# Performance work log

Measured on AMD Instinct MI355X. Metric: run time of the kernel, lower is better.

## Reference

```python
"""Hybrid streaming-encoder trunk: DEPTH post-norm (DeepNorm) layers, each with
parallel head groups (Hymba-style) mixing differential attention (ALiBi), a short
gated convolution and multi-head latent attention (decoupled rotary key), followed
by a gated MLP with a causal depthwise convolution (ConvFFN).
All mixers are chunk-causal with CHUNK = 64.

Inputs:  x (BATCH, SEQ, D_MODEL) float32, positions (BATCH, SEQ) int32, plus weights.
Output:  (BATCH, SEQ, D_MODEL) float32.
"""
import math
import jax, jax.numpy as jnp
from jax import lax

D_MODEL = 2048
BATCH = 1
SEQ = 16384
DEPTH = 2

CHUNK = 64
QBLK = 128
D_MIX = D_MODEL

A_HEADS = 6
A_DHALF = 64
A_DV = 2 * A_DHALF
A_WIDTH = A_HEADS * A_DV

B_WIDTH = 512
CONV_W = 3

C_HEADS = 6
C_NOPE = 64
C_ROPE = 32
C_DV = 128
C_WIDTH = C_HEADS * C_DV
C_Q_RANK = 512
C_KV_RANK = 256
ROPE_THETA = 10000.0

D_FF = 5632

ALPHA = (2.0 * DEPTH) ** 0.25
BETA = (8.0 * DEPTH) ** -0.25

LN_EPS = 1e-5
RMS_EPS = 1e-6
NEG = -1e30

IN_SPLITS = (768, 1536, 2304, 2816, 3328, 3840, 4352, 4608)
P_IN = 4640


def layer_norm(x, g, b):
    xf = x.astype(jnp.float32)
    mu = xf.mean(-1, keepdims=True)
    var = jnp.square(xf - mu).mean(-1, keepdims=True)
    return ((xf - mu) * lax.rsqrt(var + LN_EPS) * g.astype(jnp.float32) + b.astype(jnp.float32)).astype(x.dtype)


def rms_norm(x, g):
    xf = x.astype(jnp.float32)
    r = lax.rsqrt(jnp.mean(jnp.square(xf), -1, keepdims=True) + RMS_EPS)
    return (xf * r * g.astype(jnp.float32)).astype(x.dtype)


def causal_dwconv3(x, w):
    s = x.shape[1]
    xp = jnp.pad(x, ((0, 0), (CONV_W - 1, 0), (0, 0)))
    return sum(w[i] * xp[:, i:i + s] for i in range(CONV_W))


def rope(x, pos):
    d = x.shape[-1]
    inv_freq = ROPE_THETA ** (-jnp.arange(0, d, 2, dtype=jnp.float32) / d)
    ang = pos.astype(jnp.float32)[..., None] * inv_freq
    cos = jnp.cos(ang)[:, :, None, :]
    sin = jnp.sin(ang)[:, :, None, :]
    xf = x.astype(jnp.float32)
    x1, x2 = xf[..., : d // 2], xf[..., d // 2:]
    return jnp.concatenate([x1 * cos - x2 * sin, x1 * sin + x2 * cos], -1).astype(x.dtype)


def chunk_mask(q_idx, s):
    return (q_idx[:, None] // CHUNK) >= (jnp.arange(s)[None, :] // CHUNK)


def to_qblocks(a):
    b, h, s = a.shape[:3]
    return jnp.moveaxis(a.reshape((b, h, s // QBLK, QBLK) + a.shape[3:]), 2, 0)


def from_qblocks(a):
    nq, b, h, q, d = a.shape
    return jnp.moveaxis(a, 0, 2).reshape(b, h, nq * q, d)


def diff_attention(q, k, v, lam, pos, slopes):
    b, h, s = q.shape[:3]
    nq = s // QBLK
    scale = A_DHALF ** -0.5
    k1, k2 = k[..., 0, :], k[..., 1, :]
    pos_k = pos[:, None, None, :]
    qb = to_qblocks(q)
    pos_q = jnp.moveaxis(pos.reshape(b, nq, QBLK), 1, 0)
    idx_q = jnp.arange(s).reshape(nq, QBLK)

    def one(blk):
        qblk, pq, iq = blk
        dist = jnp.abs(pq[:, None, :, None] - pos_k).astype(jnp.float32)
        bias = -slopes[None, :, None, None] * dist
        mask = chunk_mask(iq, s)

        def probs(qh, kh):
            sc = jnp.einsum('bhqd,bhkd->bhqk', qh, kh).astype(jnp.float32) * scale + bias
            return jax.nn.softmax(jnp.where(mask, sc, NEG), axis=-1)

        p = probs(qblk[..., 0, :], k1) - lam * probs(qblk[..., 1, :], k2)
        return jnp.einsum('bhqk,bhkd->bhqd', p.astype(v.dtype), v)

    return from_qblocks(lax.map(one, (qb, pos_q, idx_q)))


def mla_attention(q, k, v):
    b, h, s = q.shape[:3]
    nq = s // QBLK
    scale = (C_NOPE + C_ROPE) ** -0.5
    qb = to_qblocks(q)
    idx_q = jnp.arange(s).reshape(nq, QBLK)

    def one(blk):
        qblk, iq = blk
        sc = jnp.einsum('bhqd,bhkd->bhqk', qblk, k).astype(jnp.float32) * scale
        p = jax.nn.softmax(jnp.where(chunk_mask(iq, s), sc, NEG), axis=-1)
        return jnp.einsum('bhqk,bhkd->bhqd', p.astype(v.dtype), v)

    return from_qblocks(lax.map(one, (qb, idx_q)))


def mixer(h, pos, lam_init, w_in, diff_lambda, diff_norm_g, conv_w,
          mla_q_norm_g, mla_kv_norm_g, w_uq, w_ukv, w_o):
    b, s, _ = h.shape
    proj = h @ w_in
    a_q, a_k, a_v, b_h, b_b, b_c, c_q, c_kv, c_kr = jnp.split(proj, IN_SPLITS, axis=-1)

    q = a_q.reshape(b, s, A_HEADS, 2, A_DHALF).transpose(0, 2, 1, 3, 4)
    k = a_k.reshape(b, s, A_HEADS, 2, A_DHALF).transpose(0, 2, 1, 3, 4)
    v = a_v.reshape(b, s, A_HEADS, A_DV).transpose(0, 2, 1, 3)
    lf = diff_lambda.astype(jnp.float32)
    lam = jnp.exp(jnp.sum(lf[0] * lf[1])) - jnp.exp(jnp.sum(lf[2] * lf[3])) + lam_init
    slopes = 2.0 ** (-8.0 * (jnp.arange(A_HEADS, dtype=jnp.float32) + 1.0) / A_HEADS)
    o_a = diff_attention(q, k, v, lam, pos, slopes)
    o_a = rms_norm(o_a, diff_norm_g) * (1.0 - lam_init)
    o_a = o_a.transpose(0, 2, 1, 3).reshape(b, s, A_WIDTH)

    o_b = b_b * causal_dwconv3(b_c * b_h, conv_w)

    cq = rms_norm(c_q, mla_q_norm_g)
    qc = (cq @ w_uq).reshape(b, s, C_HEADS, C_NOPE + C_ROPE)
    q_nope, q_pe = qc[..., :C_NOPE], rope(qc[..., C_NOPE:], pos)
    ckv = rms_norm(c_kv, mla_kv_norm_g)
    kv = (ckv @ w_ukv).reshape(b, s, C_HEADS, C_NOPE + C_DV)
    k_nope, v_c = kv[..., :C_NOPE], kv[..., C_NOPE:]
    k_pe = jnp.broadcast_to(rope(c_kr[:, :, None, :], pos), (b, s, C_HEADS, C_ROPE))
    qm = jnp.concatenate([q_nope, q_pe], -1).transpose(0, 2, 1, 3)
    km = jnp.concatenate([k_nope, k_pe], -1).transpose(0, 2, 1, 3)
    o_c = mla_attention(qm, km, v_c.transpose(0, 2, 1, 3))
    o_c = o_c.transpose(0, 2, 1, 3).reshape(b, s, C_WIDTH)

    return jnp.concatenate([o_a, o_b, o_c], -1) @ w_o


def conv_ffn(h, w_gate, w_up, conv_w, w_down):
    g = causal_dwconv3(h @ w_gate, conv_w)
    return (jax.nn.silu(g) * (h @ w_up)) @ w_down


def setup_inputs(seed: int = 0) -> dict:
    key = jax.random.key(seed)
    ks = jax.random.split(key, 24)
    n = jax.random.normal
    f32 = jnp.float32
    L = DEPTH
    x = n(ks[0], (BATCH, SEQ, D_MODEL), f32)
    offset = jax.random.randint(ks[1], (BATCH, 1), 0, 64, dtype=jnp.int32) * CHUNK
    positions = (offset + jnp.arange(SEQ, dtype=jnp.int32)[None, :]).astype(jnp.int32)
    return {
        "x": x,
        "positions": positions,
        "ln_in_g": 1.0 + 0.02 * n(ks[2], (D_MODEL,), f32),
        "ln_in_b": 0.02 * n(ks[3], (D_MODEL,), f32),
        "w_in": n(ks[4], (L, D_MODEL, P_IN), f32) * D_MODEL ** -0.5,
        "diff_lambda": 0.1 * n(ks[5], (L, 4, A_DHALF), f32),
        "diff_norm_g": 1.0 + 0.02 * n(ks[6], (L, A_DV), f32),
        "conv_w": n(ks[7], (L, CONV_W, B_WIDTH), f32) * CONV_W ** -0.5,
        "mla_q_norm_g": 1.0 + 0.02 * n(ks[8], (L, C_Q_RANK), f32),
        "mla_kv_norm_g": 1.0 + 0.02 * n(ks[9], (L, C_KV_RANK), f32),
        "w_uq": n(ks[10], (L, C_Q_RANK, C_HEADS * (C_NOPE + C_ROPE)), f32) * C_Q_RANK ** -0.5,
        "w_ukv": n(ks[11], (L, C_KV_RANK, C_HEADS * (C_NOPE + C_DV)), f32) * C_KV_RANK ** -0.5,
        "w_o": n(ks[12], (L, D_MIX, D_MODEL), f32) * (D_MIX ** -0.5 * BETA),
        "ln1_g": 1.0 + 0.02 * n(ks[13], (L, D_MODEL), f32),
        "ln1_b": 0.02 * n(ks[14], (L, D_MODEL), f32),
        "ffn_w_gate": n(ks[15], (L, D_MODEL, D_FF), f32) * D_MODEL ** -0.5,
        "ffn_w_up": n(ks[16], (L, D_MODEL, D_FF), f32) * D_MODEL ** -0.5,
        "ffn_conv_w": n(ks[17], (L, CONV_W, D_FF), f32) * CONV_W ** -0.5,
        "ffn_w_down": n(ks[18], (L, D_FF, D_MODEL), f32) * (D_FF ** -0.5 * BETA),
        "ln2_g": 1.0 + 0.02 * n(ks[19], (L, D_MODEL), f32),
        "ln2_b": 0.02 * n(ks[20], (L, D_MODEL), f32),
    }


def reference(x, positions, ln_in_g, ln_in_b, w_in, diff_lambda, diff_norm_g, conv_w,
              mla_q_norm_g, mla_kv_norm_g, w_uq, w_ukv, w_o, ln1_g, ln1_b,
              ffn_w_gate, ffn_w_up, ffn_conv_w, ffn_w_down, ln2_g, ln2_b):
    h = layer_norm(x, ln_in_g, ln_in_b)
    for l in range(DEPTH):
        lam_init = 0.8 - 0.6 * math.exp(-0.3 * l)
        m = mixer(h, positions, lam_init, w_in[l], diff_lambda[l], diff_norm_g[l], conv_w[l],
                  mla_q_norm_g[l], mla_kv_norm_g[l], w_uq[l], w_ukv[l], w_o[l])
        h = layer_norm(ALPHA * h + m, ln1_g[l], ln1_b[l])
        f = conv_ffn(h, ffn_w_gate[l], ffn_w_up[l], ffn_conv_w[l], ffn_w_down[l])
        h = layer_norm(ALPHA * h + f, ln2_g[l], ln2_b[l])
    return h
```

## Files before the change

### kernel.hip

```cpp
#include <hip/hip_runtime.h>
#include <hip/hip_cooperative_groups.h>
#include <cstdio>
#include <cstdint>
namespace cg = cooperative_groups;

constexpr int S = 16384, DM = 2048, NLAYER = 2, PIN = 4640, PINP = 4864, DFF = 5632;
constexpr int CQR = 512, CKVR = 256, NUQ = 576, NUQP = 768, NUKV = 1152, NUKVP = 1280;
constexpr float LN_EPS = 1e-5f, RMS_EPS = 1e-6f;
constexpr float ALPHA_DN = 1.4142135623730951f;
constexpr float LOG2E = 1.4426950408889634f;
constexpr float QSCALE_A = 0.125f * LOG2E;
constexpr float QSCALE_C = 0.10206207261596577f * LOG2E;
__device__ __forceinline__ int lane_id_v() { int l; asm volatile("v_mbcnt_lo_u32_b32 %0, -1, 0\n\tv_mbcnt_hi_u32_b32 %0, -1, %0" : "=v"(l)); return l; }
namespace pg8 {
#define PG8_LAS __attribute__((address_space(3)))
typedef unsigned short bf16_t;
typedef short bf16x8 __attribute__((ext_vector_type(8)));
typedef float f32x4 __attribute__((ext_vector_type(4)));
typedef unsigned u32x4 __attribute__((ext_vector_type(4)));
constexpr int BM = 256, BK = 64, HALF = 128, HTB = HALF * BK * 2  , STAGE_BYTES = 8 * HTB, NXCD = 8, WGM = 8;

__host__ __device__ __forceinline__ int lds_byte(int r, int c) { const int st = (r >> 4) * 2 + (c >> 5), rr = r & 15, cc = c & 31, ob = rr * 64 + cc * 2; return st * 1024 + (ob ^ (((ob >> 9) & 1) << 5)); }
__host__ __device__ __forceinline__ void stage_rc(int b, int& R, int& C) { const int st = b / 1024, sb = b % 1024, swz = sb ^ (((sb >> 9) & 1) << 5); R = (st >> 1) * 16 + swz / 64; C = (st & 1) * 32 + (swz % 64) / 2; }
__host__ __device__ __forceinline__ int perm32(int rho) { const int n = rho >> 4, i = rho & 15; return 8 * (i >> 2) + 4 * n + (i & 3); }

struct Unit { int pm, pn; };
struct Gemm { const bf16_t* A; const bf16_t* Bt; int M, N, K; };

struct StaticOrder {
    int nM, nN, nwg, G, c;
    __host__ __device__ void init(int M, int N, int G_, int c_) { nM = M / BM; nN = N / BM; nwg = nM * nN; G = G_; c = c_; }
    __host__ __device__ bool next(int i, Unit& u) const {
        const long L = (long)i * G + c; if (L >= nwg) return false;
        int wgid = (int)L; { const int q = nwg / NXCD, r = nwg % NXCD, xcd = wgid % NXCD, off = wgid / NXCD; wgid = (xcd < r ? xcd * (q + 1) : r * (q + 1) + (xcd - r) * q) + off; }
        const int nig = WGM * nN, gid = wgid / nig, fm = gid * WGM, gsz = (nM - fm) < WGM ? (nM - fm) : WGM;
        u.pm = fm + ((wgid % nig) % gsz); u.pn = (wgid % nig) / gsz; return true;
    }
    __device__ __forceinline__ void a_ready(const Unit&) const {}
    __device__ __forceinline__ void done(const Unit&) const {}
};

__device__ __forceinline__ unsigned cvt_pk_bf16(float lo, float hi) { unsigned r; asm volatile("v_cvt_pk_bf16_f32 %0, %1, %2" : "=v"(r) : "v"(lo), "v"(hi)); return r; }
typedef float f32x2 __attribute__((ext_vector_type(2)));
template <class Epi, class Sched, bool ALIGN_EPI = false, bool SP2 = false>
__device__ __forceinline__ void gemm_phase(PG8_LAS unsigned char* lds, const Gemm g, const Sched& S, const Epi& E) {
    int tid_ = threadIdx.x; asm volatile("" : "+v"(tid_));
    const int tid = tid_, wid = __builtin_amdgcn_readfirstlane(tid >> 6), lane = tid & 63, wr = wid >> 2, wc = wid & 3, fr = lane & 15, fq = lane >> 4;
    const int K = g.K, nt = K / BK;
    unsigned voffA[2], voffB[2];
#pragma unroll
    for (int i = 0; i < 2; ++i) { int R, C; stage_rc(tid * 16 + i * 8192, R, C); const int Rb = Epi::PERM ? ((R & ~31) + perm32(R & 31)) : R;
        voffA[i] = (unsigned)(R * K + C) * 2u; voffB[i] = (unsigned)(Rb * K + C) * 2u; }
    const size_t kstep = (size_t)(BK * 2);
    const size_t hstep = (size_t)HALF * K * 2;
    const size_t tstep = 2 * hstep;
    const unsigned ldsw = (unsigned)wid * 1024u;
    const int aoff = lds_byte(wr * 64 + fr, fq * 8), boff = lds_byte(wc * 32 + fr, fq * 8);
#define PG8_SA(b, h) (((b) * 2 + (h)) * HTB)
#define PG8_SB(b, h) ((4 + (b) * 2 + (h)) * HTB)
#define PG8_STAGE(bufoff, gbase, voff) do { _Pragma("unroll") for (int _i = 0; _i < 2; ++_i) \
        __builtin_amdgcn_global_load_lds((const unsigned*)((const char*)(gbase) + (voff)[_i]), (PG8_LAS unsigned*)(lds + (bufoff) + ldsw + _i * 8192), 16, 0, 0); } while (0)
#define PG8_LDA(dst, b, h) do { _Pragma("unroll") for (int m = 0; m < 4; ++m) _Pragma("unroll") for (int k = 0; k < 2; ++k) dst[m][k] = *(const PG8_LAS bf16x8*)(lds + PG8_SA(b, h) + aoff + m * 2048 + k * 1024); } while (0)
#define PG8_LDB(dst, b, h) do { _Pragma("unroll") for (int n = 0; n < 2; ++n) _Pragma("unroll") for (int k = 0; k < 2; ++k) dst[n][k] = *(const PG8_LAS bf16x8*)(lds + PG8_SB(b, h) + boff + n * 2048 + k * 1024); } while (0)
#define PG8_MMA(ai, bj, At, Bt) do { __builtin_amdgcn_s_setprio(1); _Pragma("unroll") for (int m = 0; m < 4; ++m) _Pragma("unroll") for (int n = 0; n < 2; ++n) _Pragma("unroll") for (int k = 0; k < 2; ++k) \
        acc[ai][bj][m][n] = __builtin_amdgcn_mfma_f32_16x16x32_bf16(Bt[n][k], At[m][k], acc[ai][bj][m][n], 0, 0, 0); __builtin_amdgcn_s_setprio(0); } while (0)
#define PG8_WAIT_V(n) asm volatile("s_waitcnt vmcnt(" #n ")" ::: "memory")
#define PG8_WAIT_L(n) asm volatile("s_waitcnt lgkmcnt(" #n ")" ::: "memory")
#define PG8_BAR __builtin_amdgcn_s_barrier()
#define PG8_SCHED __builtin_amdgcn_sched_barrier(0)
    Unit cur, nxt; int ui = 0;
    if (!S.next(0, cur)) return;
    f32x4 acc[2][2][4][2];
#pragma unroll
    for (int a = 0; a < 2; ++a)
#pragma unroll
        for (int b = 0; b < 2; ++b)
#pragma unroll
            for (int m = 0; m < 4; ++m)
#pragma unroll
                for (int n = 0; n < 2; ++n) acc[a][b][m][n] = (f32x4){0.f, 0.f, 0.f, 0.f};
    bf16x8 At[4][2], B0[2][2], B1[2][2];
    const char* cA = (const char*)g.A + (size_t)cur.pm * tstep; const char* cB = (const char*)g.Bt + (size_t)cur.pn * tstep;
    S.a_ready(cur);
    if constexpr (SP2) {
        PG8_STAGE(PG8_SB(0, 0), cB, voffB); PG8_STAGE(PG8_SB(0, 1), cB + hstep, voffB); PG8_STAGE(PG8_SA(0, 0), cA, voffA); PG8_STAGE(PG8_SA(0, 1), cA + hstep, voffA);
        if (wr == 1) PG8_BAR;
        PG8_WAIT_V(2); PG8_BAR;
        PG8_STAGE(PG8_SB(1, 0), cB + kstep, voffB); PG8_STAGE(PG8_SA(1, 0), cA + kstep, voffA); PG8_STAGE(PG8_SB(1, 1), cB + hstep + kstep, voffB);
        PG8_WAIT_V(6); PG8_BAR;
    } else {
        PG8_STAGE(PG8_SB(0, 0), cB, voffB); PG8_STAGE(PG8_SA(0, 0), cA, voffA); PG8_STAGE(PG8_SB(0, 1), cB + hstep, voffB); PG8_STAGE(PG8_SA(0, 1), cA + hstep, voffA);
        if (wr == 1) PG8_BAR;
        PG8_WAIT_V(4); PG8_BAR;
        PG8_STAGE(PG8_SB(1, 0), cB + kstep, voffB); PG8_STAGE(PG8_SA(1, 0), cA + kstep, voffA); PG8_STAGE(PG8_SB(1, 1), cB + hstep + kstep, voffB);
        PG8_WAIT_V(6); PG8_BAR;
    }
    for (;;) {
        const bool has_next = S.next(ui + 1, nxt);
        const char* nA = has_next ? (const char*)g.A + (size_t)nxt.pm * tstep : cA; const char* nB = has_next ? (const char*)g.Bt + (size_t)nxt.pn * tstep : cB;
        for (int t = 0; t < nt; t += 2) {
            const bool last = (t == nt - 2);
            const char* a1 = cA + (size_t)(t + 1) * kstep;
            const char* a2 = last ? nA : cA + (size_t)(t + 2) * kstep; const char* b2 = last ? nB : cB + (size_t)(t + 2) * kstep;
            const char* a3 = a2 + kstep; const char* b3 = b2 + kstep;
            if (last && has_next) S.a_ready(nxt);
            if constexpr (SP2) {
            PG8_LDB(B0, 0, 0); PG8_LDB(B1, 0, 1); PG8_SCHED; PG8_LDA(At, 0, 0); PG8_STAGE(PG8_SA(1, 1), a1 + hstep, voffA);
            PG8_WAIT_V(8); PG8_WAIT_L(0); PG8_BAR; PG8_MMA(0, 0, At, B0); PG8_MMA(0, 1, At, B1); PG8_BAR; PG8_SCHED;
            PG8_LDA(At, 0, 1); PG8_STAGE(PG8_SB(0, 0), b2, voffB); PG8_STAGE(PG8_SB(0, 1), b2 + hstep, voffB); PG8_STAGE(PG8_SA(0, 0), a2, voffA);
            PG8_WAIT_V(8); PG8_WAIT_L(0); PG8_BAR; PG8_MMA(1, 0, At, B0); PG8_MMA(1, 1, At, B1); PG8_BAR; PG8_SCHED;
            PG8_LDB(B0, 1, 0); PG8_LDB(B1, 1, 1); PG8_SCHED; PG8_LDA(At, 1, 0); PG8_STAGE(PG8_SA(0, 1), a2 + hstep, voffA);
            PG8_WAIT_V(8); PG8_WAIT_L(0); PG8_BAR; PG8_MMA(0, 0, At, B0); PG8_MMA(0, 1, At, B1); PG8_BAR; PG8_SCHED;
            PG8_LDA(At, 1, 1); PG8_STAGE(PG8_SB(1, 0), b3, voffB); PG8_STAGE(PG8_SB(1, 1), b3 + hstep, voffB); PG8_STAGE(PG8_SA(1, 0), a3, voffA);
            PG8_WAIT_V(8); PG8_WAIT_L(0); PG8_BAR; PG8_MMA(1, 0, At, B0); PG8_MMA(1, 1, At, B1); PG8_BAR; PG8_SCHED;
            } else {
            PG8_LDB(B0, 0, 0); PG8_SCHED; PG8_LDA(At, 0, 0); PG8_STAGE(PG8_SA(1, 1), a1 + hstep, voffA);
            PG8_WAIT_L(8); PG8_BAR; PG8_WAIT_L(0); PG8_MMA(0, 0, At, B0); PG8_BAR; PG8_SCHED;
            PG8_LDB(B1, 0, 1); PG8_STAGE(PG8_SB(0, 0), b2, voffB);
            PG8_BAR; PG8_WAIT_L(0); PG8_MMA(0, 1, At, B1); PG8_BAR;
            PG8_LDA(At, 0, 1); PG8_STAGE(PG8_SA(0, 0), a2, voffA);
            PG8_BAR; PG8_WAIT_L(0); PG8_MMA(1, 0, At, B0); PG8_BAR; PG8_SCHED;
            PG8_STAGE(PG8_SB(0, 1), b2 + hstep, voffB);
            PG8_WAIT_V(6); PG8_BAR; PG8_MMA(1, 1, At, B1); PG8_BAR;
            PG8_LDB(B0, 1, 0); PG8_SCHED; PG8_LDA(At, 1, 0); PG8_STAGE(PG8_SA(0, 1), a2 + hstep, voffA);
            PG8_WAIT_L(8); PG8_BAR; PG8_WAIT_L(0); PG8_MMA(0, 0, At, B0); PG8_BAR; PG8_SCHED;
            PG8_LDB(B1, 1, 1); PG8_STAGE(PG8_SB(1, 0), b3, voffB);
            PG8_BAR; PG8_WAIT_L(0); PG8_MMA(0, 1, At, B1); PG8_BAR;
            PG8_LDA(At, 1, 1); PG8_STAGE(PG8_SA(1, 0), a3, voffA);
            PG8_BAR; PG8_WAIT_L(0); PG8_MMA(1, 0, At, B0); PG8_BAR; PG8_SCHED;
            PG8_STAGE(PG8_SB(1, 1), b3 + hstep, voffB);
            PG8_WAIT_V(6); PG8_BAR; PG8_MMA(1, 1, At, B1); PG8_BAR;
            }
        }
        if constexpr (ALIGN_EPI) { if (wr == 0) PG8_BAR; }
        if constexpr (!Epi::AFTER_DRAIN) { E(acc, cur, wr, wc, fr, fq); S.done(cur); }
        if (!has_next) break;
#pragma unroll
        for (int a = 0; a < 2; ++a)
#pragma unroll
            for (int b = 0; b < 2; ++b)
#pragma unroll
                for (int m = 0; m < 4; ++m)
#pragma unroll
                    for (int n = 0; n < 2; ++n) acc[a][b][m][n] = (f32x4){0.f, 0.f, 0.f, 0.f};
        cur = nxt; cA = nA; cB = nB; ++ui;
        if constexpr (ALIGN_EPI) { if (wr == 1) PG8_BAR; }
    }
    PG8_WAIT_V(0);
    if constexpr (!ALIGN_EPI) { if (wr == 0) PG8_BAR; }
    PG8_BAR;
    if constexpr (Epi::AFTER_DRAIN) { E.fused(acc, cur, wr, wc, fr, fq, lds, wid, lane); S.done(cur); }
#undef PG8_SA
#undef PG8_SB
#undef PG8_STAGE
#undef PG8_LDA
#undef PG8_LDB
#undef PG8_MMA
#undef PG8_WAIT_V
#undef PG8_WAIT_L
#undef PG8_BAR
#undef PG8_SCHED
}
}

namespace pg8 {
__device__ __forceinline__ u32x4 pack8(const f32x4 a, const f32x4 b, float sc) {
    u32x4 w; w.x = cvt_pk_bf16(a[0] * sc, a[1] * sc); w.y = cvt_pk_bf16(a[2] * sc, a[3] * sc); w.z = cvt_pk_bf16(b[0] * sc, b[1] * sc); w.w = cvt_pk_bf16(b[2] * sc, b[3] * sc); return w;
}
struct EpiProj {
    static constexpr bool PERM = true, AFTER_DRAIN = false;
    bf16_t *Aq, *Ak, *Av, *Bh, *Bb, *Bc, *cq, *ckv, *ckr; float* ssq;
    __device__ __forceinline__ void operator()(const f32x4 (&acc)[2][2][4][2], const Unit& u, int wr, int wc, int fr_, int fq_) const {
        const int ln_ = lane_id_v(), fr = ln_ & 15, fq = ln_ >> 4; (void)fr_; (void)fq_;
        const int pn = u.pn; bf16_t* base; int ldc, colt, ssqi = -1, valid = 256; float sc = 1.f;
        if (pn < 3) { base = Aq; ldc = 768; colt = pn * 256; sc = QSCALE_A; }
        else if (pn < 6) { base = Ak; ldc = 768; colt = (pn - 3) * 256; }
        else if (pn < 9) { base = Av; ldc = 768; colt = (pn - 6) * 256; }
        else if (pn < 11) { base = Bh; ldc = 512; colt = (pn - 9) * 256; }
        else if (pn < 13) { base = Bb; ldc = 512; colt = (pn - 11) * 256; }
        else if (pn < 15) { base = Bc; ldc = 512; colt = (pn - 13) * 256; }
        else if (pn < 17) { base = cq; ldc = 512; colt = (pn - 15) * 256; ssqi = (pn - 15) * 4 + wc; }
        else if (pn < 18) { base = ckv; ldc = 256; colt = 0; ssqi = 8 + wc; }
        else { base = ckr; ldc = 32; colt = 0; valid = 32; }
        const int row0 = u.pm * BM + wr * 64 + fr, cl = wc * 32 + 8 * fq;
#pragma unroll
        for (int ai = 0; ai < 2; ++ai)
#pragma unroll
            for (int m = 0; m < 4; ++m) {
                const int row = row0 + ai * HALF + m * 16; bf16_t* rowp = base + (size_t)row * ldc + colt + cl;
                float q = 0.f;
#pragma unroll
                for (int bj = 0; bj < 2; ++bj) {
                    const f32x4 v0 = acc[ai][bj][m][0], v1 = acc[ai][bj][m][1];
                    q += (v0[0] * v0[0] + v0[1] * v0[1]) + (v0[2] * v0[2] + v0[3] * v0[3]) + (v1[0] * v1[0] + v1[1] * v1[1]) + (v1[2] * v1[2] + v1[3] * v1[3]);
                    if (cl + bj * HALF < valid) *(u32x4*)(rowp + bj * HALF) = pack8(v0, v1, sc);
                }
                if (ssqi >= 0) { q += __shfl_xor(q, 16); q += __shfl_xor(q, 32); if (fq == 0) ssq[(size_t)row * 12 + ssqi] = q; }
            }
    }
};
struct EpiQm {
    static constexpr bool PERM = true, AFTER_DRAIN = false;
    bf16_t* qm; const float* ssq; const float* cost; const float* sint;
    __device__ __forceinline__ void operator()(const f32x4 (&acc)[2][2][4][2], const Unit& u, int wr, int wc, int fr_, int fq_) const {
        const int ln_ = lane_id_v(), fr = ln_ & 15, fq = ln_ >> 4; (void)fr_; (void)fq_;
        const int row0 = u.pm * BM + wr * 64 + fr;
#pragma unroll
        for (int ai = 0; ai < 2; ++ai)
#pragma unroll
            for (int m = 0; m < 4; ++m) {
                const int row = row0 + ai * HALF + m * 16;
                const f32x4 s0 = *(const f32x4*)(ssq + (size_t)row * 12), s1 = *(const f32x4*)(ssq + (size_t)row * 12 + 4);
                const float rq = 1.0f / sqrtf((((s0[0] + s0[1]) + (s0[2] + s0[3])) + ((s1[0] + s1[1]) + (s1[2] + s1[3]))) * (1.0f / CQR) + RMS_EPS);
#pragma unroll
                for (int bj = 0; bj < 2; ++bj) {
                    const int g32 = u.pn * 8 + bj * 4 + wc;
                    if (g32 >= NUQ / 32) continue;
                    f32x4 v0 = acc[ai][bj][m][0] * rq, v1 = acc[ai][bj][m][1] * rq;
                    if (g32 % 3 == 2) {
                        f32x4 p0, p1;
#pragma unroll
                        for (int i = 0; i < 4; ++i) { p0[i] = __shfl_xor(v0[i], 32); p1[i] = __shfl_xor(v1[i], 32); }
                        const int j0 = (fq & 1) * 8;
                        const f32x4 c0 = *(const f32x4*)(cost + (size_t)row * 16 + j0), c1 = *(const f32x4*)(cost + (size_t)row * 16 + j0 + 4);
                        f32x4 n0 = *(const f32x4*)(sint + (size_t)row * 16 + j0), n1 = *(const f32x4*)(sint + (size_t)row * 16 + j0 + 4);
                        if (fq < 2) { n0 = -n0; n1 = -n1; }
                        v0 = v0 * c0 + p0 * n0; v1 = v1 * c1 + p1 * n1;
                    }
                    *(u32x4*)(qm + (size_t)row * NUQ + g32 * 32 + 8 * fq) = pack8(v0, v1, QSCALE_C);
                }
            }
    }
};
struct EpiKv {
    static constexpr bool PERM = true, AFTER_DRAIN = false;
    bf16_t* km; bf16_t* vc; const float* ssq;
    __device__ __forceinline__ void operator()(const f32x4 (&acc)[2][2][4][2], const Unit& u, int wr, int wc, int fr_, int fq_) const {
        const int ln_ = lane_id_v(), fr = ln_ & 15, fq = ln_ >> 4; (void)fr_; (void)fq_;
        const int row0 = u.pm * BM + wr * 64 + fr;
#pragma unroll
        for (int ai = 0; ai < 2; ++ai)
#pragma unroll
            for (int m = 0; m < 4; ++m) {
                const int row = row0 + ai * HALF + m * 16;
                const f32x4 s0 = *(const f32x4*)(ssq + (size_t)row * 12 + 8);
                const float rk = 1.0f / sqrtf(((s0[0] + s0[1]) + (s0[2] + s0[3])) * (1.0f / CKVR) + RMS_EPS);
#pragma unroll
                for (int bj = 0; bj < 2; ++bj) {
                    const int c8 = u.pn * 256 + bj * HALF + wc * 32 + 8 * fq;
                    if (c8 >= NUKV) continue;
                    bf16_t* dst = (c8 < 384) ? km + (size_t)row * NUQ + (c8 >> 6) * 96 + (c8 & 63) : vc + (size_t)row * 768 + (c8 - 384);
                    *(u32x4*)dst = pack8(acc[ai][bj][m][0], acc[ai][bj][m][1], rk);
                }
            }
    }
};
struct EpiResid {
    static constexpr bool PERM = false, AFTER_DRAIN = false;
    float* h;
    __device__ __forceinline__ void operator()(const f32x4 (&acc)[2][2][4][2], const Unit& u, int wr, int wc, int fr_, int fq_) const {
        const int ln_ = lane_id_v(), fr = ln_ & 15, fq = ln_ >> 4; (void)fr_; (void)fq_;
        const int row0 = u.pm * BM + wr * 64 + fr, col0 = u.pn * BM + wc * 32 + 4 * fq;
#pragma unroll
        for (int ai = 0; ai < 2; ++ai)
#pragma unroll
            for (int m = 0; m < 4; ++m) {
                float* rowp = h + (size_t)(row0 + ai * HALF + m * 16) * DM + col0;
                f32x4 t[2][2];
#pragma unroll
                for (int bj = 0; bj < 2; ++bj)
#pragma unroll
                    for (int n = 0; n < 2; ++n) t[bj][n] = *(const f32x4*)(rowp + bj * HALF + n * 16);
#pragma unroll
                for (int bj = 0; bj < 2; ++bj)
#pragma unroll
                    for (int n = 0; n < 2; ++n) *(f32x4*)(rowp + bj * HALF + n * 16) = t[bj][n] * ALPHA_DN + acc[ai][bj][m][n];
                asm volatile("" ::: "memory");
            }
    }
};
struct EpiGateUp {
    static constexpr bool PERM = true, AFTER_DRAIN = false;
    bf16_t* a; const float* cw; float* GS; float* US;
    __device__ __forceinline__ void operator()(const f32x4 (&acc)[2][2][4][2], const Unit& u, int wr, int wc, int fr_, int fq_) const {
        const int ln_ = lane_id_v(), fr = ln_ & 15, fq = ln_ >> 4; (void)fr_; (void)fq_;
        const int ch0 = u.pn * 128 + wc * 32 + 8 * fq, lane = fq * 16 + fr;
        const int src1 = (lane & 48) | ((fr - 1) & 15), src2 = (lane & 48) | ((fr - 2) & 15);
        f32x4 w0[2], w1[2], w2[2];
#pragma unroll
        for (int n = 0; n < 2; ++n) { w0[n] = *(const f32x4*)(cw + ch0 + 4 * n); w1[n] = *(const f32x4*)(cw + DFF + ch0 + 4 * n); w2[n] = *(const f32x4*)(cw + 2 * DFF + ch0 + 4 * n); }
#pragma unroll
        for (int ai = 0; ai < 2; ++ai) {
            const int span = u.pm * 4 + ai * 2 + wr;
            f32x4 q1[2] = {(f32x4){0.f, 0.f, 0.f, 0.f}, (f32x4){0.f, 0.f, 0.f, 0.f}}, q2[2] = {(f32x4){0.f, 0.f, 0.f, 0.f}, (f32x4){0.f, 0.f, 0.f, 0.f}};
#pragma unroll
            for (int m = 0; m < 4; ++m) {
                f32x4 o[2];
#pragma unroll
                for (int n = 0; n < 2; ++n) {
                    const f32x4 g = acc[ai][0][m][n], up = acc[ai][1][m][n]; f32x4 s1, s2;
#pragma unroll
                    for (int i = 0; i < 4; ++i) { s1[i] = __shfl(g[i], src1); s2[i] = __shfl(g[i], src2); }
                    f32x4 p1, p2;
#pragma unroll
                    for (int i = 0; i < 4; ++i) { p1[i] = fr >= 1 ? s1[i] : q1[n][i]; p2[i] = fr >= 2 ? s2[i] : q2[n][i]; }
                    q1[n] = s1; q2[n] = s2;
                    const f32x4 cv = w0[n] * p2 + w1[n] * p1 + w2[n] * g;
#pragma unroll
                    for (int i = 0; i < 4; ++i) o[n][i] = cv[i] * up[i] * __builtin_amdgcn_rcpf(1.0f + __builtin_amdgcn_exp2f(-LOG2E * cv[i]));
                    if (m == 0 && fr < 2) { *(f32x4*)(GS + ((size_t)span * 4 + fr) * DFF + ch0 + 4 * n) = g; *(f32x4*)(US + ((size_t)span * 2 + fr) * DFF + ch0 + 4 * n) = up; }
                    if (m == 3 && fr >= 14) *(f32x4*)(GS + ((size_t)span * 4 + fr - 12) * DFF + ch0 + 4 * n) = g;
                }
                const int row = u.pm * BM + ai * HALF + wr * 64 + m * 16 + fr;
                *(u32x4*)(a + (size_t)row * DFF + ch0) = pack8(o[0], o[1], 1.0f);
            }
        }
    }
};
}

namespace att {
typedef unsigned short bf16_t;
typedef short bf16x8 __attribute__((ext_vector_type(8)));
typedef short s16x4 __attribute__((ext_vector_type(4)));
typedef float f32x16 __attribute__((ext_vector_type(16)));
typedef float f32x4 __attribute__((ext_vector_type(4)));
typedef unsigned u32x4 __attribute__((ext_vector_type(4)));
#define SBAR() __builtin_amdgcn_sched_barrier(0)
#define ALAS __attribute__((address_space(3)))
constexpr int SHM_V = 64 * 128 * 2, SHM_KMAX = 64 * (96 * 2 + 16);
constexpr int L_V = 0, L_K = 2 * SHM_V, L_POS = L_K + 2 * SHM_KMAX, L_WS = L_POS + 2 * 64 * 4, L_END = L_WS + 8 * 64 * 4;
constexpr float THR = 8.f;
__device__ __forceinline__ int v_st(int k, int c) { const int kk = (k & ~0xC) | ((k & 4) << 1) | ((k & 8) >> 1); return ((kk >> 3) * 4 + (c >> 5)) * 512 + ((kk & 7) * 32 + (c & 31)) * 2; }
__device__ __forceinline__ int v_rd_base(int lane) { return ((lane & 3) << 3) | (((lane >> 2) & 3) << 6) | (((lane >> 4) & 1) << 5) | (((lane >> 5) & 1) << 8); }
constexpr int v_rd_off(int d0, int ks, int half) { return d0 * 512 + ks * 4096 + half * 2048; }
__device__ __forceinline__ int crow(int r, int hi) { return (r & 3) + 8 * (r >> 2) + 4 * hi; }
__device__ __forceinline__ unsigned cvtpk(float lo, float hi) { unsigned r; asm volatile("v_cvt_pk_bf16_f32 %0, %1, %2" : "=v"(r) : "v"(lo), "v"(hi)); return r; }

__device__ __forceinline__ void partialSM(f32x16& p0, f32x16& p1, float& m_reg, float& alpha) {
    float pmax = p0[0];
#pragma unroll
    for (int r = 1; r < 16; ++r) pmax = fmaxf(pmax, p0[r]);
#pragma unroll
    for (int r = 0; r < 16; ++r) pmax = fmaxf(pmax, p1[r]);
    { auto rr = __builtin_amdgcn_permlane32_swap(__float_as_uint(pmax), __float_as_uint(pmax), false, false);
      pmax = fmaxf(__uint_as_float(rr[0]), __uint_as_float(rr[1])); }
    float mn;
    if (__builtin_expect(__all((pmax - m_reg) <= THR), 1)) { mn = m_reg; alpha = 1.f; }
    else { mn = fmaxf(m_reg, pmax); alpha = __builtin_amdgcn_exp2f(m_reg - mn); m_reg = mn; }
#pragma unroll
    for (int r = 0; r < 16; ++r) { p0[r] -= mn; p1[r] -= mn; }
#pragma unroll
    for (int r = 0; r < 16; ++r) p0[r] = __builtin_amdgcn_exp2f(p0[r]);
}
__device__ __forceinline__ void finishSM(f32x16& p0, f32x16& p1, float alpha, float& l_reg, bf16x8& pa0, bf16x8& pa1, bf16x8& pa2, bf16x8& pa3) {
#pragma unroll
    for (int r = 0; r < 16; ++r) p1[r] = __builtin_amdgcn_exp2f(p1[r]);
    float ps = 0;
#pragma unroll
    for (int r = 0; r < 16; ++r) ps += p0[r];
#pragma unroll
    for (int r = 0; r < 16; ++r) ps += p1[r];
    { auto rr = __builtin_amdgcn_permlane32_swap(__float_as_uint(ps), __float_as_uint(ps), false, false);
      ps = __uint_as_float(rr[0]) + __uint_as_float(rr[1]); }
    l_reg = l_reg * alpha + ps;
#define PK4(P, B_, OUT) do { unsigned a0 = cvtpk(P[B_+0], P[B_+1]), a1 = cvtpk(P[B_+2], P[B_+3]);                          \
        unsigned b0 = cvtpk(P[B_+4], P[B_+5]), b1 = cvtpk(P[B_+6], P[B_+7]);                                             \
        auto r0 = __builtin_amdgcn_permlane32_swap(a0, b0, false, false); auto r1 = __builtin_amdgcn_permlane32_swap(a1, b1, false, false); \
        u32x4 w = {r0[0], r1[0], r0[1], r1[1]}; OUT = *reinterpret_cast<bf16x8*>(&w); } while (0)
    PK4(p0, 0, pa0); PK4(p0, 8, pa1); PK4(p1, 0, pa2); PK4(p1, 8, pa3);
#undef PK4
}
template <int DQK, bool ALIBI>
__device__ __forceinline__ void qkt(f32x16& p0, f32x16& p1, const ALAS char* kb, const bf16x8* qr, bool act, const ALAS float* pk, float posq, float nslope, int hi) {
    constexpr int KP = DQK * 2 + 16;
    if (!act) { const float NEG = -__builtin_inff();
#pragma unroll
        for (int r = 0; r < 16; ++r) { p0[r] = NEG; p1[r] = NEG; } return; }
    if (ALIBI) {
#pragma unroll
        for (int g = 0; g < 4; ++g) {
            const f32x4 k0 = *(const ALAS f32x4*)(pk + 8 * g + 4 * hi), k1 = *(const ALAS f32x4*)(pk + 32 + 8 * g + 4 * hi);
#pragma unroll
            for (int i = 0; i < 4; ++i) { p0[4 * g + i] = fabsf(posq - k0[i]) * nslope; p1[4 * g + i] = fabsf(posq - k1[i]) * nslope; }
        }
    } else { p0 = f32x16{}; p1 = f32x16{}; }
#pragma unroll
    for (int d0 = 0; d0 < DQK / 16; ++d0) {
        const bf16x8 b0 = *(const ALAS bf16x8*)(kb + d0 * 32);
        const bf16x8 b1 = *(const ALAS bf16x8*)(kb + 32 * KP + d0 * 32);
        p0 = __builtin_amdgcn_mfma_f32_32x32x16_bf16(b0, qr[d0], p0, 0, 0, 0);
        p1 = __builtin_amdgcn_mfma_f32_32x32x16_bf16(b1, qr[d0], p1, 0, 0, 0); }
}
template <int VB>
__device__ __forceinline__ void pv_tile(f32x16* o, int vb0, bf16x8 pa0, bf16x8 pa1, bf16x8 pa2, bf16x8 pa3, bool act) {
    if (!act) return;
#define TRRD(dst, off) asm volatile("ds_read_b64_tr_b16 %0, %1 offset:%2" : "=&v"(dst) : "v"(vb0), "i"(off) : "memory")
#define PV_D0(d0) do { s16x4 l0, l1, l2, l3, h0, h1, h2, h3; constexpr int b_ = VB * SHM_V + v_rd_off(d0, 0, 0); \
        TRRD(l0, b_); TRRD(h0, b_ + 2048); TRRD(l1, b_ + 4096); TRRD(h1, b_ + 6144); TRRD(l2, b_ + 8192); TRRD(h2, b_ + 10240); TRRD(l3, b_ + 12288); TRRD(h3, b_ + 14336); \
        asm volatile("s_waitcnt lgkmcnt(0)" ::: "memory"); SBAR();   \
        o[d0] = __builtin_amdgcn_mfma_f32_32x32x16_bf16(pa0, (bf16x8){l0[0], l0[1], l0[2], l0[3], h0[0], h0[1], h0[2], h0[3]}, o[d0], 0, 0, 0);   \
        o[d0] = __builtin_amdgcn_mfma_f32_32x32x16_bf16(pa1, (bf16x8){l1[0], l1[1], l1[2], l1[3], h1[0], h1[1], h1[2], h1[3]}, o[d0], 0, 0, 0);   \
        o[d0] = __builtin_amdgcn_mfma_f32_32x32x16_bf16(pa2, (bf16x8){l2[0], l2[1], l2[2], l2[3], h2[0], h2[1], h2[2], h2[3]}, o[d0], 0, 0, 0);   \
        o[d0] = __builtin_amdgcn_mfma_f32_32x32x16_bf16(pa3, (bf16x8){l3[0], l3[1], l3[2], l3[3], h3[0], h3[1], h3[2], h3[3]}, o[d0], 0, 0, 0); } while (0)
    PV_D0(0); PV_D0(1); PV_D0(2); PV_D0(3);
#undef PV_D0
#undef TRRD
}
__device__ __forceinline__ void alibi(f32x16& p0, f32x16& p1, const float* pk, float posq, float nslope, int hi) {
#pragma unroll
    for (int g = 0; g < 4; ++g) {
        const f32x4 k0 = *(const f32x4*)(pk + 8 * g + 4 * hi), k1 = *(const f32x4*)(pk + 32 + 8 * g + 4 * hi);
#pragma unroll
        for (int i = 0; i < 4; ++i) { p0[4 * g + i] = fmaf(fabsf(posq - k0[i]), nslope, p0[4 * g + i]); p1[4 * g + i] = fmaf(fabsf(posq - k1[i]), nslope, p1[4 * g + i]); }
    }
}
template <int DQK, bool ALIBI>
__device__ __forceinline__ void attn_pass(ALAS char* lds, const bf16_t* __restrict__ Qh, int ldq, const bf16_t* __restrict__ Kh, int ldk, const bf16_t* __restrict__ Vh, int ldv,
                                          const float* __restrict__ posf, int q0, float nslope, f32x16 (&o)[4]) {
    constexpr int ND = DQK / 16, CH = DQK / 8, KP = DQK * 2 + 16, SHM_K = 64 * KP;
    int tid_ = threadIdx.x; asm volatile("" : "+v"(tid_));
    const int tid = tid_, wid = __builtin_amdgcn_readfirstlane(tid >> 6), lane = tid & 63, r32 = lane & 31, hi = lane >> 5;
    const int NT = (q0 + 256) / 64, nact = q0 / 64 + (wid >> 1) + 1;
    ALAS char* V_lds = lds + L_V; ALAS char* K_lds = lds + L_K; ALAS float* pos_lds = (ALAS float*)(lds + L_POS); ALAS float* ws = (ALAS float*)(lds + L_WS) + wid * 64; ALAS float* li_l = ws; ALAS float* al_l = ws + 32;
    bf16x8 qr[ND];
#pragma unroll
    for (int d0 = 0; d0 < ND; ++d0) qr[d0] = *(const bf16x8*)(Qh + (size_t)(q0 + wid * 32 + r32) * ldq + d0 * 16 + hi * 8);
    const float posq = ALIBI ? posf[q0 + wid * 32 + r32] : 0.f;
    const int k0key = tid / CH, k0ch = tid - k0key * CH; const int i1 = tid + 512; const bool has1 = (CH == 12) && (tid < 256); const int k1key = i1 / CH, k1ch = i1 - k1key * CH;
    const int sr = tid >> 4, sc = (tid & 15) * 8, vst0 = v_st(sr, sc), vst1 = v_st(32 + sr, sc);
    const int vb0 = (int)(unsigned)(uintptr_t)V_lds + v_rd_base(lane);
    const ALAS char* kfr = K_lds + r32 * KP + hi * 16;
    bf16x8 st_k0, st_k1 = {}, st_v0, st_v1; float st_p = 0.f;
#define VMW() asm volatile("s_waitcnt vmcnt(0)" ::: "memory")
#define SLOAD(t) do { const int kb_ = (t) * 64; st_k0 = *(const bf16x8*)(Kh + (size_t)(kb_ + k0key) * ldk + k0ch * 8); if (CH == 12) { if (has1) st_k1 = *(const bf16x8*)(Kh + (size_t)(kb_ + k1key) * ldk + k1ch * 8); } \
        st_v0 = *(const bf16x8*)(Vh + (size_t)(kb_ + sr) * ldv + sc); st_v1 = *(const bf16x8*)(Vh + (size_t)(kb_ + 32 + sr) * ldv + sc); if (ALIBI) { if (tid < 64) st_p = posf[kb_ + tid]; } } while (0)
#define SWRITE(bf) do { *(ALAS bf16x8*)(K_lds + (bf) * SHM_K + k0key * KP + k0ch * 16) = st_k0; if (CH == 12) { if (has1) *(ALAS bf16x8*)(K_lds + (bf) * SHM_K + k1key * KP + k1ch * 16) = st_k1; } \
        *(ALAS bf16x8*)(V_lds + (bf) * SHM_V + vst0) = st_v0; *(ALAS bf16x8*)(V_lds + (bf) * SHM_V + vst1) = st_v1; if (ALIBI) { if (tid < 64) pos_lds[(bf) * 64 + tid] = st_p; } } while (0)
#define RESC(a) do { if (__any((a) < 1.f)) { if (hi == 0) al_l[r32] = (a); asm volatile("s_waitcnt lgkmcnt(0)" ::: "memory");              \
                     _Pragma("unroll") for (int d_ = 0; d_ < 4; ++d_) _Pragma("unroll") for (int r = 0; r < 16; ++r) o[d_][r] *= al_l[crow(r, hi)]; } } while (0)
#define ACT(t) ((t) < nact)
    float m_reg = -1e30f, l_reg = 0.f;
#pragma unroll
    for (int d0 = 0; d0 < 4; ++d0) o[d0] = f32x16{};
    f32x16 pA0, pA1, pB0, pB1; float alA, alB; bf16x8 pa0, pa1, pa2, pa3;
    SLOAD(0); VMW(); SWRITE(0); __syncthreads();
    SLOAD(1);
    SBAR(); qkt<DQK, ALIBI>(pA0, pA1, kfr, qr, true, pos_lds, posq, nslope, hi);
    partialSM(pA0, pA1, m_reg, alA);
    VMW(); SWRITE(1); __syncthreads();
#define HALF_STEP(PX0, PX1, alX, PY0, PY1, alY, t, KB, VB, SB) do {                                                      \
        SBAR(); qkt<DQK, ALIBI>(PX0, PX1, kfr + (KB) * SHM_K, qr, ACT(t), pos_lds + (KB) * 64, posq, nslope, hi);              \
        finishSM(PY0, PY1, alY, l_reg, pa0, pa1, pa2, pa3); SBAR();                                                      \
        SLOAD((t) + 1); SBAR();                                                                                          \
        pv_tile<VB>(o, vb0, pa0, pa1, pa2, pa3, ACT((t) - 1));                                                          \
        partialSM(PX0, PX1, m_reg, alX);                                                                                 \
        __syncthreads();                                                                                                 \
        VMW(); SWRITE(SB);                                                                                               \
        RESC(alX); __syncthreads(); } while (0)
    for (int t = 1; t + 1 < NT; t += 2) {
        HALF_STEP(pB0, pB1, alB, pA0, pA1, alA, t, 1, 0, 0);
        HALF_STEP(pA0, pA1, alA, pB0, pB1, alB, t + 1, 0, 1, 1);
    }
    SBAR(); qkt<DQK, ALIBI>(pB0, pB1, kfr + SHM_K, qr, ACT(NT - 1), pos_lds + 64, posq, nslope, hi);
    finishSM(pA0, pA1, alA, l_reg, pa0, pa1, pa2, pa3); SBAR();
    pv_tile<0>(o, vb0, pa0, pa1, pa2, pa3, ACT(NT - 2));
    partialSM(pB0, pB1, m_reg, alB); RESC(alB);
    finishSM(pB0, pB1, alB, l_reg, pa0, pa1, pa2, pa3); SBAR();
    pv_tile<1>(o, vb0, pa0, pa1, pa2, pa3, ACT(NT - 1));
    if (hi == 0) li_l[r32] = l_reg; asm volatile("s_waitcnt lgkmcnt(0)" ::: "memory");
#pragma unroll
    for (int r = 0; r < 16; ++r) { const float rl = __builtin_amdgcn_rcpf(li_l[crow(r, hi)]);
#pragma unroll
        for (int d0 = 0; d0 < 4; ++d0) o[d0][r] *= rl; }
    __syncthreads();
#undef HALF_STEP
#undef ACT
#undef RESC
#undef SWRITE
#undef SLOAD
#undef VMW
}
__device__ __forceinline__ void store_o_bf16(const f32x16 (&o)[4], bf16_t* Ow  , int ldo, int r32, int hi) {
#pragma unroll
    for (int r = 0; r < 16; ++r) { const int orow = crow(r, hi);
#pragma unroll
        for (int d0 = 0; d0 < 4; ++d0) { const float v = o[d0][r]; const float vn = __shfl_xor(v, 1);
            if ((r32 & 1) == 0) *(unsigned*)(Ow + (size_t)orow * ldo + d0 * 32 + r32) = cvtpk(v, vn); } }
}
#undef SBAR
}

#define LAS __attribute__((address_space(3)))
typedef unsigned short bf16;
typedef unsigned v4u __attribute__((ext_vector_type(4)));
typedef unsigned v2u __attribute__((ext_vector_type(2)));
typedef float f32x4 __attribute__((ext_vector_type(4)));
#ifndef ATT_NO_DIFF
#define ATT_NO_DIFF 0
#endif
#ifndef ATT_NO_MLA
#define ATT_NO_MLA 0
#endif
#ifndef ALIBI_ON
#define ALIBI_ON true
#endif
#ifndef PHMASK
#define PHMASK 0x1ff
#endif
#define EN(k) (((PHMASK) >> (k)) & 1)
constexpr int NWAVES = 8;
constexpr int RING_BYTES = 131072, MISC_OFF = RING_BYTES, LDS_BYTES = 147456;
static_assert(att::L_END <= RING_BYTES, "attention LDS");
constexpr size_t MiB = 1u << 20;
constexpr size_t WS_CTL = 0, WS_WIN = 1 * MiB, WS_WUQ = 20 * MiB, WS_WUKV = 21 * MiB, WS_WO = 22 * MiB, WS_WGU = 30 * MiB, WS_WDN = 74 * MiB;
constexpr size_t WS_POSF = 96 * MiB, WS_COS = 97 * MiB, WS_SIN = 98 * MiB, WS_SSQ = 99 * MiB, WS_HB = 100 * MiB, WS_SCR = 164 * MiB;
constexpr size_t WS_AQ = WS_SCR, WS_AK = WS_SCR + 24 * MiB, WS_AV = WS_SCR + 48 * MiB, WS_BH = WS_SCR + 72 * MiB, WS_BB = WS_SCR + 88 * MiB, WS_BC = WS_SCR + 104 * MiB,
                 WS_CQ = WS_SCR + 120 * MiB, WS_CKV = WS_SCR + 136 * MiB, WS_CKR = WS_SCR + 144 * MiB, WS_QM = WS_SCR + 146 * MiB, WS_KM = WS_SCR + 164 * MiB, WS_VC = WS_SCR + 182 * MiB,
                 WS_STASH = WS_SCR + 206 * MiB;
constexpr size_t WS_A = WS_SCR, WS_GS = WS_SCR + 176 * MiB, WS_US = WS_SCR + 198 * MiB;
constexpr size_t WS_END = WS_SCR + 238 * MiB;
static_assert(WS_WIN + (size_t)PINP * DM * 2 <= WS_WUQ && WS_WGU + (size_t)2 * DFF * DM * 2 <= WS_WDN && WS_WDN + (size_t)DM * DFF * 2 <= WS_POSF, "weight map");
static_assert((size_t)S * DFF * 2 <= 176 * MiB && (size_t)(S / 64) * 4 * DFF * 4 <= 22 * MiB && (size_t)(S / 64) * 2 * DFF * 4 <= 11 * MiB, "ffn map");

__device__ __forceinline__ unsigned f2bf(float f) { unsigned u = __builtin_bit_cast(unsigned, f); return (u + 0x7fffu + ((u >> 16) & 1u)) >> 16; }
__device__ __forceinline__ unsigned pk2(float lo, float hi) { return f2bf(lo) | (f2bf(hi) << 16); }
__device__ __forceinline__ float bf2f(unsigned short b) { return __builtin_bit_cast(float, (unsigned)b << 16); }
__device__ __forceinline__ float bflo(unsigned w) { return __builtin_bit_cast(float, w << 16); }
__device__ __forceinline__ float bfhi(unsigned w) { return __builtin_bit_cast(float, w & 0xffff0000u); }
__device__ __forceinline__ float wave_sum(float v) {
#pragma unroll
    for (int o = 1; o < 64; o <<= 1) v += __shfl_xor(v, o);
    return v;
}
template <int MODE> __device__ __forceinline__ int dst_row(int n, int up) {
    if (MODE == 1) return ((n >> 7) << 8) + (n & 127) + up * 128;
    if (MODE == 2) { const int h = n / 192, w = n - h * 192; return w < 64 ? h * 64 + w : 384 + h * 128 + (w - 64); }
    return n;
}
template <int MODE> __device__ __forceinline__ void transpose_item(const float* __restrict__ W, int K, int N, bf16* __restrict__ WT, int up, const float* __restrict__ rs, LAS float* scr, int item, int lane) {
    const int nblk = N / 32, kb = item / nblk, nb = item - kb * nblk, k0 = 64 * kb, n0 = 32 * nb;
#pragma unroll 8
    for (int i = 0; i < 32; ++i) { const int kk = 2 * i + (lane >> 5); float v = W[(size_t)(k0 + kk) * N + n0 + (lane & 31)]; if (rs) v *= rs[k0 + kk]; scr[kk * 33 + (lane & 31)] = v; }
    asm volatile("s_waitcnt lgkmcnt(0)" ::: "memory");
    const int c = lane & 7;
#pragma unroll
    for (int j = 0; j < 4; ++j) { const int n = (lane >> 3) + 8 * j; const LAS float* s = scr + (8 * c) * 33 + n;
        v4u o; o.x = pk2(s[0 * 33], s[1 * 33]); o.y = pk2(s[2 * 33], s[3 * 33]); o.z = pk2(s[4 * 33], s[5 * 33]); o.w = pk2(s[6 * 33], s[7 * 33]);
        *(v4u*)(WT + (size_t)dst_row<MODE>(n0 + n, up) * K + k0 + 8 * c) = o; }
    asm volatile("s_waitcnt lgkmcnt(0)" ::: "memory");
}
struct Args {
    const float* x; const int* pos; const float *ln_in_g, *ln_in_b, *w_in, *diff_lambda, *diff_norm_g, *conv_w, *mla_q_norm_g, *mla_kv_norm_g, *w_uq, *w_ukv, *w_o, *ln1_g, *ln1_b,
        *ffn_w_gate, *ffn_w_up, *ffn_conv_w, *ffn_w_down, *ln2_g, *ln2_b;
    float* out; unsigned char* ws; int ph_lo, ph_hi;
};
typedef const __attribute__((address_space(4))) Args* ArgP;
__device__ __forceinline__ void convert_weights(ArgP a, int l, unsigned char* ws, LAS float* scr, int gw, int NGW, int lane) {
    constexpr int I_IN = (DM / 64) * (PIN / 32), I_UQ = (CQR / 64) * (NUQ / 32), I_UKV = (CKVR / 64) * (NUKV / 32), I_O = (DM / 64) * (DM / 32), I_G = (DM / 64) * (DFF / 32), I_D = (DFF / 64) * (DM / 32);
    constexpr int NITEMS = I_IN + I_UQ + I_UKV + I_O + 2 * I_G + I_D;
    for (int it = gw; it < NITEMS; it += NGW) {
        int r = it;
        if (r < I_IN) { transpose_item<0>(a->w_in + (size_t)l * DM * PIN, DM, PIN, (bf16*)(ws + WS_WIN), 0, nullptr, scr, r, lane); continue; } r -= I_IN;
        if (r < I_UQ) { transpose_item<0>(a->w_uq + (size_t)l * CQR * NUQ, CQR, NUQ, (bf16*)(ws + WS_WUQ), 0, a->mla_q_norm_g + l * CQR, scr, r, lane); continue; } r -= I_UQ;
        if (r < I_UKV) { transpose_item<2>(a->w_ukv + (size_t)l * CKVR * NUKV, CKVR, NUKV, (bf16*)(ws + WS_WUKV), 0, a->mla_kv_norm_g + l * CKVR, scr, r, lane); continue; } r -= I_UKV;
        if (r < I_O) { transpose_item<0>(a->w_o + (size_t)l * DM * DM, DM, DM, (bf16*)(ws + WS_WO), 0, nullptr, scr, r, lane); continue; } r -= I_O;
        if (r < I_G) { transpose_item<1>(a->ffn_w_gate + (size_t)l * DM * DFF, DM, DFF, (bf16*)(ws + WS_WGU), 0, nullptr, scr, r, lane); continue; } r -= I_G;
        if (r < I_G) { transpose_item<1>(a->ffn_w_up + (size_t)l * DM * DFF, DM, DFF, (bf16*)(ws + WS_WGU), 1, nullptr, scr, r, lane); continue; } r -= I_G;
        transpose_item<0>(a->ffn_w_down + (size_t)l * DFF * DM, DFF, DM, (bf16*)(ws + WS_WDN), 0, nullptr, scr, r, lane);
    }
}
__device__ __forceinline__ void ln_row(const float* xin, float* hout, bf16* hb, const float* __restrict__ g, const float* __restrict__ b, int lane) {
    const f32x4* xr = (const f32x4*)xin + lane;
    f32x4 v[8]; float s = 0.f;
#pragma unroll
    for (int j = 0; j < 8; ++j) { v[j] = xr[64 * j]; s += (v[j].x + v[j].y) + (v[j].z + v[j].w); }
    const float mean = wave_sum(s) * (1.f / DM); float s2 = 0.f;
#pragma unroll
    for (int j = 0; j < 8; ++j) { v[j] = v[j] - mean; s2 += (v[j].x * v[j].x + v[j].y * v[j].y) + (v[j].z * v[j].z + v[j].w * v[j].w); }
    const float rstd = 1.f / sqrtf(wave_sum(s2) * (1.f / DM) + LN_EPS);
    f32x4* ho = (f32x4*)hout + lane; v2u* o8 = (v2u*)hb + lane;
#pragma unroll
    for (int j = 0; j < 8; ++j) { const f32x4 gg = ((const f32x4*)g)[64 * j + lane], bb = ((const f32x4*)b)[64 * j + lane]; const f32x4 y = v[j] * rstd * gg + bb;
        ho[64 * j] = y; v2u w; w.x = pk2(y.x, y.y); w.y = pk2(y.z, y.w); o8[64 * j] = w; }
}
__device__ __forceinline__ void sincos_f32(float x, float& sn, float& cs) {
    const float k = __builtin_rintf(x * 0.636619772f);
    float y = __builtin_fmaf(-k, 1.570796371e+00f, x); y = __builtin_fmaf(-k, -4.371138829e-08f, y);
    const float y2 = y * y;
    float sp = 2.86567956e-6f; sp = sp * y2 - 1.98559923e-4f; sp = sp * y2 + 8.33338592e-3f; sp = sp * y2 - 1.66666672e-1f; const float sy = __builtin_fmaf(y * y2, sp, y);
    float cp = 2.44677067e-5f; cp = cp * y2 - 1.38877297e-3f; cp = cp * y2 + 4.16666567e-2f; cp = cp * y2 - 0.5f; const float cy = __builtin_fmaf(y2, cp, 1.0f);
    const int q = (int)k & 3;
    const float s_ = (q & 1) ? cy : sy, c_ = (q & 1) ? sy : cy;
    sn = (q & 2) ? -s_ : s_; cs = ((q + 1) & 2) ? -c_ : c_;
}
__device__ __forceinline__ float inv_freq16(int j) {
    float v = 1.000000000e+00f;
    v = j == 1 ? 5.623413324e-01f : v; v = j == 2 ? 3.162277639e-01f : v; v = j == 3 ? 1.778279394e-01f : v; v = j == 4 ? 1.000000015e-01f : v; v = j == 5 ? 5.623413250e-02f : v;
    v = j == 6 ? 3.162277490e-02f : v; v = j == 7 ? 1.778279431e-02f : v; v = j == 8 ? 9.999999776e-03f : v; v = j == 9 ? 5.623413250e-03f : v; v = j == 10 ? 3.162277630e-03f : v;
    v = j == 11 ? 1.778279431e-03f : v; v = j == 12 ? 1.000000047e-03f : v; v = j == 13 ? 5.623413017e-04f : v; v = j == 14 ? 3.162277571e-04f : v; v = j == 15 ? 1.778279402e-04f : v;
    return v;
}

__global__ void __launch_bounds__(NWAVES * 64, 2) mk_fwd(Args a) {
    extern __shared__ __attribute__((aligned(16))) unsigned char lds[];
    cg::grid_group grid = cg::this_grid();
    const int G = gridDim.x, NGW = G * NWAVES, NGT = G * NWAVES * 64;
    LAS unsigned char* ldsl = (LAS unsigned char*)lds;
    volatile LAS unsigned* MISC = (volatile LAS unsigned*)(ldsl + MISC_OFF);

    for (int ph = a.ph_lo; ph < a.ph_hi; ++ph) {
        ArgP ap = (ArgP)__builtin_amdgcn_kernarg_segment_ptr(); asm volatile("" : "+s"(ap));
        unsigned char* ws = ap->ws;
        float* hres = ap->out;
        bf16* hb = (bf16*)(ws + WS_HB);
        float* posf = (float*)(ws + WS_POSF); float* cost = (float*)(ws + WS_COS); float* sint = (float*)(ws + WS_SIN); float* ssq = (float*)(ws + WS_SSQ);
        unsigned* qctr = (unsigned*)(ws + WS_CTL);
        if (ph == 0 && EN(0)) {
            int tid_ = threadIdx.x; asm volatile("" : "+v"(tid_)); const int tid = tid_, lane = tid & 63, wave = __builtin_amdgcn_readfirstlane(tid >> 6), gw = blockIdx.x * NWAVES + wave, gt = blockIdx.x * (NWAVES * 64) + tid; (void)gt; (void)gw; (void)lane;
            if (blockIdx.x == 0 && tid < 2 * NLAYER) __hip_atomic_store(qctr + 64 * tid, 0u, __ATOMIC_RELAXED, __HIP_MEMORY_SCOPE_AGENT);
            convert_weights(ap, 0, ws, (LAS float*)(ldsl + wave * 16384), gw, NGW, lane);
            for (int m = gw; m < S; m += NGW) ln_row(ap->x + (size_t)m * DM, hres + (size_t)m * DM, hb + (size_t)m * DM, ap->ln_in_g, ap->ln_in_b, lane);
            for (int i = gt; i < S * 16; i += NGT) { const int s = i >> 4, j = i & 15; const float p = (float)ap->pos[s];
                float sn, cs; sincos_f32(p * inv_freq16(j), sn, cs); cost[i] = cs; sint[i] = sn; if (j == 0) posf[s] = p; }
        } else {
            const int l = (ph - 1) / 9, sub = (ph - 1) % 9;
            const float lam_init = l == 0 ? 0.2f : 0.35550906759096927f;
            if (sub == 0 && EN(1)) {
                pg8::Gemm g{hb, (const bf16*)(ws + WS_WIN), S, PINP, DM}; pg8::StaticOrder so; so.init(S, PINP, G, (int)blockIdx.x);
                pg8::EpiProj E{(bf16*)(ws + WS_AQ), (bf16*)(ws + WS_AK), (bf16*)(ws + WS_AV), (bf16*)(ws + WS_BH), (bf16*)(ws + WS_BB), (bf16*)(ws + WS_BC), (bf16*)(ws + WS_CQ), (bf16*)(ws + WS_CKV), (bf16*)(ws + WS_CKR), ssq};
                pg8::gemm_phase<pg8::EpiProj, pg8::StaticOrder, true, true>(ldsl, g, so, E);
            } else if (sub == 1 && EN(2)) {
                int tid_ = threadIdx.x; asm volatile("" : "+v"(tid_)); const int tid = tid_, lane = tid & 63, wave = __builtin_amdgcn_readfirstlane(tid >> 6), gw = blockIdx.x * NWAVES + wave, gt = blockIdx.x * (NWAVES * 64) + tid; (void)gt; (void)gw; (void)lane;
                const bf16* ckr = (const bf16*)(ws + WS_CKR); bf16* km = (bf16*)(ws + WS_KM);
                for (int s0 = gw * 4; s0 < S; s0 += NGW * 4) { const int s = s0 + (lane >> 4), j = lane & 15;
                    const float x1 = bf2f(ckr[s * 32 + j]), x2 = bf2f(ckr[s * 32 + 16 + j]), c = cost[s * 16 + j], sn = sint[s * 16 + j];
                    const unsigned short o1 = (unsigned short)f2bf(x1 * c - x2 * sn), o2 = (unsigned short)f2bf(x2 * c + x1 * sn);
#pragma unroll
                    for (int h = 0; h < 6; ++h) { km[(size_t)s * NUQ + h * 96 + 64 + j] = o1; km[(size_t)s * NUQ + h * 96 + 80 + j] = o2; } }
                { const bf16* Bh = (const bf16*)(ws + WS_BH); const bf16* Bb = (const bf16*)(ws + WS_BB); const bf16* Bc = (const bf16*)(ws + WS_BC); const float* cw = ap->conv_w + (size_t)l * 3 * 512;
                  const int c = lane * 8; float w[3][8];
#pragma unroll
                  for (int i = 0; i < 3; ++i) { const f32x4 u0 = *(const f32x4*)(cw + i * 512 + c), u1 = *(const f32x4*)(cw + i * 512 + c + 4); w[i][0] = u0.x; w[i][1] = u0.y; w[i][2] = u0.z; w[i][3] = u0.w; w[i][4] = u1.x; w[i][5] = u1.y; w[i][6] = u1.z; w[i][7] = u1.w; }
                  for (int t = gw; t < S; t += NGW) {
                      float acc[8] = {0.f, 0.f, 0.f, 0.f, 0.f, 0.f, 0.f, 0.f};
#pragma unroll
                      for (int i = 0; i < 3; ++i) { const int tt = t - 2 + i; if (tt < 0) continue;
                          const v4u hv = *(const v4u*)(Bh + (size_t)tt * 512 + c), cv = *(const v4u*)(Bc + (size_t)tt * 512 + c);
                          acc[0] += w[i][0] * bflo(hv.x) * bflo(cv.x); acc[1] += w[i][1] * bfhi(hv.x) * bfhi(cv.x); acc[2] += w[i][2] * bflo(hv.y) * bflo(cv.y); acc[3] += w[i][3] * bfhi(hv.y) * bfhi(cv.y);
                          acc[4] += w[i][4] * bflo(hv.z) * bflo(cv.z); acc[5] += w[i][5] * bfhi(hv.z) * bfhi(cv.z); acc[6] += w[i][6] * bflo(hv.w) * bflo(cv.w); acc[7] += w[i][7] * bfhi(hv.w) * bfhi(cv.w); }
                      const v4u bv = *(const v4u*)(Bb + (size_t)t * 512 + c); v4u o;
                      o.x = pk2(acc[0] * bflo(bv.x), acc[1] * bfhi(bv.x)); o.y = pk2(acc[2] * bflo(bv.y), acc[3] * bfhi(bv.y)); o.z = pk2(acc[4] * bflo(bv.z), acc[5] * bfhi(bv.z)); o.w = pk2(acc[6] * bflo(bv.w), acc[7] * bfhi(bv.w));
                      *(v4u*)(hb + (size_t)t * DM + 768 + c) = o; } }
                { pg8::Gemm g{(const bf16*)(ws + WS_CQ), (const bf16*)(ws + WS_WUQ), S, NUQP, CQR}; pg8::StaticOrder so; so.init(S, NUQP, G, (int)blockIdx.x);
                  pg8::EpiQm E{(bf16*)(ws + WS_QM), ssq, cost, sint};
                  pg8::gemm_phase<pg8::EpiQm, pg8::StaticOrder, true, true>(ldsl, g, so, E); }
                { pg8::Gemm g{(const bf16*)(ws + WS_CKV), (const bf16*)(ws + WS_WUKV), S, NUKVP, CKVR}; pg8::StaticOrder so; so.init(S, NUKVP, G, (int)blockIdx.x);
                  pg8::EpiKv E{km, (bf16*)(ws + WS_VC), ssq};
                  pg8::gemm_phase<pg8::EpiKv, pg8::StaticOrder, true, true>(ldsl, g, so, E); }
            } else if (sub == 2 && EN(3)) {
                float lam; { const int lane = lane_id_v(); const float* dl = ap->diff_lambda + (size_t)l * 256;
                  lam = __expf(wave_sum(dl[lane] * dl[64 + lane])) - __expf(wave_sum(dl[128 + lane] * dl[192 + lane])) + lam_init; }
                if (!ATT_NO_DIFF) for (;;) {
                    if (threadIdx.x == 0) MISC[0] = __hip_atomic_fetch_add(qctr + 64 * (2 * l), 1u, __ATOMIC_RELAXED, __HIP_MEMORY_SCOPE_AGENT);
                    __syncthreads(); const unsigned u = MISC[0]; __syncthreads();
                    if (u >= 384u) break;
                    const int qb = 63 - (int)(u / 6u), h = (int)(u % 6u), q0 = qb * 256;
                    att::f32x16 o[4];
                    const float nslope = -LOG2E * __builtin_amdgcn_exp2f(-8.0f * (float)(h + 1) / 6.0f);
                    for (int mp = 0; mp < 2; ++mp) {
                        att::attn_pass<64, ALIBI_ON>((LAS char*)ldsl, (const bf16*)(ws + WS_AQ) + h * 128 + mp * 64, 768, (const bf16*)(ws + WS_AK) + h * 128 + mp * 64, 768, (const bf16*)(ws + WS_AV) + h * 128, 768, posf, q0, nslope, o);
                        const int ln2 = lane_id_v(), wv2 = __builtin_amdgcn_readfirstlane(threadIdx.x >> 6);
                        float* st = (float*)(ws + WS_STASH) + (((size_t)blockIdx.x * NWAVES + wv2) * 64 + ln2) * 64;
                        if (mp == 0) {
#pragma unroll
                            for (int d0 = 0; d0 < 4; ++d0)
#pragma unroll
                                for (int r = 0; r < 16; r += 4) *(f32x4*)(st + d0 * 16 + r) = (f32x4){o[d0][r], o[d0][r + 1], o[d0][r + 2], o[d0][r + 3]};
                        } else {
                            asm volatile("s_waitcnt vmcnt(0)" ::: "memory");
#pragma unroll
                            for (int d0 = 0; d0 < 4; ++d0)
#pragma unroll
                                for (int r = 0; r < 16; r += 4) { const f32x4 sv = *(const f32x4*)(st + d0 * 16 + r);
#pragma unroll
                                    for (int i = 0; i < 4; ++i) o[d0][r + i] = sv[i] - lam * o[d0][r + i]; }
                        }
                    }
                    const int ln3 = lane_id_v(), r32 = ln3 & 31, hi = ln3 >> 5, wv3 = __builtin_amdgcn_readfirstlane(threadIdx.x >> 6);
                    const float* dng = ap->diff_norm_g + (size_t)l * 128; float gc[4];
#pragma unroll
                    for (int d0 = 0; d0 < 4; ++d0) gc[d0] = dng[d0 * 32 + r32] * (1.0f - lam_init);
#pragma unroll
                    for (int r = 0; r < 16; ++r) { float ss = (o[0][r] * o[0][r] + o[1][r] * o[1][r]) + (o[2][r] * o[2][r] + o[3][r] * o[3][r]);
                        ss += __shfl_xor(ss, 1); ss += __shfl_xor(ss, 2); ss += __shfl_xor(ss, 4); ss += __shfl_xor(ss, 8); ss += __shfl_xor(ss, 16);
                        const float rs = 1.0f / sqrtf(ss * (1.0f / 128.0f) + RMS_EPS);
#pragma unroll
                        for (int d0 = 0; d0 < 4; ++d0) o[d0][r] *= rs * gc[d0]; }
                    att::store_o_bf16(o, hb + (size_t)(q0 + wv3 * 32) * DM + h * 128, DM, r32, hi);
                }
                if (!ATT_NO_MLA) for (;;) {
                    if (threadIdx.x == 0) MISC[0] = __hip_atomic_fetch_add(qctr + 64 * (2 * l + 1), 1u, __ATOMIC_RELAXED, __HIP_MEMORY_SCOPE_AGENT);
                    __syncthreads(); const unsigned u = MISC[0]; __syncthreads();
                    if (u >= 384u) break;
                    const int qb = 63 - (int)(u / 6u), h = (int)(u % 6u), q0 = qb * 256;
                    att::f32x16 o[4];
                    att::attn_pass<96, false>((LAS char*)ldsl, (const bf16*)(ws + WS_QM) + h * 96, NUQ, (const bf16*)(ws + WS_KM) + h * 96, NUQ, (const bf16*)(ws + WS_VC) + h * 128, 768, posf, q0, 0.f, o);
                    const int ln3 = lane_id_v(), r32 = ln3 & 31, hi = ln3 >> 5, wv3 = __builtin_amdgcn_readfirstlane(threadIdx.x >> 6);
                    att::store_o_bf16(o, hb + (size_t)(q0 + wv3 * 32) * DM + 1280 + h * 128, DM, r32, hi);
                }
            } else if (sub == 3 && EN(4)) {
                pg8::Gemm g{hb, (const bf16*)(ws + WS_WO), S, DM, DM}; pg8::StaticOrder so; so.init(S, DM, G, (int)blockIdx.x);
                pg8::EpiResid E{hres};
                pg8::gemm_phase<pg8::EpiResid, pg8::StaticOrder, true, true>(ldsl, g, so, E);
            } else if ((sub == 4 || sub == 8) && EN(5)) {
                int tid_ = threadIdx.x; asm volatile("" : "+v"(tid_)); const int tid = tid_, lane = tid & 63, wave = __builtin_amdgcn_readfirstlane(tid >> 6), gw = blockIdx.x * NWAVES + wave, gt = blockIdx.x * (NWAVES * 64) + tid; (void)gt; (void)gw; (void)lane;
                const float* g_ = (sub == 4 ? ap->ln1_g : ap->ln2_g) + (size_t)l * DM; const float* b_ = (sub == 4 ? ap->ln1_b : ap->ln2_b) + (size_t)l * DM;
                for (int m = gw; m < S; m += NGW) ln_row(hres + (size_t)m * DM, hres + (size_t)m * DM, hb + (size_t)m * DM, g_, b_, lane);
                if (sub == 8 && l + 1 < NLAYER) convert_weights(ap, l + 1, ws, (LAS float*)(ldsl + wave * 16384), gw, NGW, lane);
            } else if (sub == 5 && EN(6)) {
                pg8::Gemm g{hb, (const bf16*)(ws + WS_WGU), S, 2 * DFF, DM}; pg8::StaticOrder so; so.init(S, 2 * DFF, G, (int)blockIdx.x);
                pg8::EpiGateUp E{(bf16*)(ws + WS_A), ap->ffn_conv_w + (size_t)l * 3 * DFF, (float*)(ws + WS_GS), (float*)(ws + WS_US)};
                pg8::gemm_phase<pg8::EpiGateUp, pg8::StaticOrder, true, true>(ldsl, g, so, E);
            } else if (sub == 6 && EN(7)) {
                int tid_ = threadIdx.x; asm volatile("" : "+v"(tid_)); const int tid = tid_, lane = tid & 63, wave = __builtin_amdgcn_readfirstlane(tid >> 6), gw = blockIdx.x * NWAVES + wave, gt = blockIdx.x * (NWAVES * 64) + tid; (void)gt; (void)gw; (void)lane;
                const float* cw = ap->ffn_conv_w + (size_t)l * 3 * DFF; const float* GS = (const float*)(ws + WS_GS); const float* US = (const float*)(ws + WS_US); bf16* A = (bf16*)(ws + WS_A);
                for (int i = gt; i < (S / 64) * DFF; i += NGT) { const int span = i / DFF, ch = i - span * DFF;
                    const float gm2 = span ? GS[((size_t)(span - 1) * 4 + 2) * DFF + ch] : 0.f, gm1 = span ? GS[((size_t)(span - 1) * 4 + 3) * DFF + ch] : 0.f;
                    const float g0 = GS[((size_t)span * 4 + 0) * DFF + ch], g1 = GS[((size_t)span * 4 + 1) * DFF + ch], u0 = US[((size_t)span * 2 + 0) * DFF + ch], u1 = US[((size_t)span * 2 + 1) * DFF + ch];
                    const float w0 = cw[ch], w1 = cw[DFF + ch], w2 = cw[2 * DFF + ch];
                    const float c0 = w0 * gm2 + w1 * gm1 + w2 * g0, c1 = w0 * gm1 + w1 * g0 + w2 * g1;
                    A[(size_t)(span * 64) * DFF + ch] = (bf16)f2bf(c0 * u0 / (1.0f + __expf(-c0)));
                    A[(size_t)(span * 64 + 1) * DFF + ch] = (bf16)f2bf(c1 * u1 / (1.0f + __expf(-c1))); }
            } else if (sub == 7 && EN(8)) {
                pg8::Gemm g{(const bf16*)(ws + WS_A), (const bf16*)(ws + WS_WDN), S, DM, DFF}; pg8::StaticOrder so; so.init(S, DM, G, (int)blockIdx.x);
                pg8::EpiResid E{hres};
                pg8::gemm_phase<pg8::EpiResid, pg8::StaticOrder, true, true>(ldsl, g, so, E);
            }
        }
        if (ph + 1 < a.ph_hi) grid.sync();
    }
}

extern "C" void kernel_launch(void* const* d_in, const int* in_sizes, int n_in, void* d_out, int out_size, void* d_ws, size_t ws_size, hipStream_t stream) {
    static int grid = 0;
    if (grid == 0) {
        if (n_in != 21 || in_sizes[0] != S * DM || out_size != S * DM || ws_size < WS_END) { fprintf(stderr, "kernel_launch: unexpected shapes (n_in %d, in0 %d, out %d, ws %zu < %zu)\n", n_in, n_in > 0 ? in_sizes[0] : -1, out_size, ws_size, (size_t)WS_END); grid = -1; return; }
        int dev = 0, cus = 0, per_cu = 0;
        if (hipGetDevice(&dev) != hipSuccess || hipDeviceGetAttribute(&cus, hipDeviceAttributeMultiprocessorCount, dev) != hipSuccess) { grid = -1; return; }
        if (hipFuncSetAttribute((const void*)mk_fwd, hipFuncAttributeMaxDynamicSharedMemorySize, LDS_BYTES) != hipSuccess) { fprintf(stderr, "kernel_launch: hipFuncSetAttribute failed\n"); grid = -1; return; }
        if (hipOccupancyMaxActiveBlocksPerMultiprocessor(&per_cu, (const void*)mk_fwd, NWAVES * 64, LDS_BYTES) != hipSuccess || per_cu < 1) { fprintf(stderr, "kernel_launch: occupancy query says %d\n", per_cu); per_cu = 1; }
        (void)hipGetLastError();
        grid = cus * per_cu;
    }
    if (grid < 0) return;
    Args a{};
    a.x = (const float*)d_in[0]; a.pos = (const int*)d_in[1]; a.ln_in_g = (const float*)d_in[2]; a.ln_in_b = (const float*)d_in[3]; a.w_in = (const float*)d_in[4]; a.diff_lambda = (const float*)d_in[5];
    a.diff_norm_g = (const float*)d_in[6]; a.conv_w = (const float*)d_in[7]; a.mla_q_norm_g = (const float*)d_in[8]; a.mla_kv_norm_g = (const float*)d_in[9]; a.w_uq = (const float*)d_in[10]; a.w_ukv = (const float*)d_in[11];
    a.w_o = (const float*)d_in[12]; a.ln1_g = (const float*)d_in[13]; a.ln1_b = (const float*)d_in[14]; a.ffn_w_gate = (const float*)d_in[15]; a.ffn_w_up = (const float*)d_in[16]; a.ffn_conv_w = (const float*)d_in[17];
    a.ffn_w_down = (const float*)d_in[18]; a.ln2_g = (const float*)d_in[19]; a.ln2_b = (const float*)d_in[20];
    a.out = (float*)d_out; a.ws = (unsigned char*)d_ws; a.ph_lo = 0; a.ph_hi = 1 + 9 * NLAYER;
    void* args[] = {&a};
    const hipError_t e = hipLaunchCooperativeKernel((const void*)mk_fwd, dim3(grid), dim3(NWAVES * 64), args, LDS_BYTES, stream);
    if (e != hipSuccess) fprintf(stderr, "kernel_launch: cooperative launch failed: %s (grid %d)\n", hipGetErrorString(e), grid);
}
```

Before: 6.766 ms.

## Restructure attention softmax pipeline and replace grid sync with XCD-hierarchical barrier

Reworks the attention inner loop. Keys are now traversed from the last tile backwards, and the max subtraction is folded into the QK^T accumulator init: the ALiBi bias is precomputed per key, and a fast path skips fabs when every key position is at or below every query position. Separate K/V staging and wave groups split the work. Grid-wide cooperative syncs after the first phase are replaced with a custom two-level barrier that uses per-XCD atomic counters. Probe macros (PROBE_SUB/PROBE_VAR) allow a phase to be repeated for timing; they are off by default. The custom barrier adds timeout and spin-cap logic and carries risk of memory-ordering bugs.

After: 6.444 ms. 4.8% less time.

```diff
diff --git a/kernel.hip b/kernel.hip
--- a/kernel.hip
+++ b/kernel.hip
@@ -1,3 +1,5 @@
+#define PROBE_SUB -1
+#define PROBE_VAR 0
 #include <hip/hip_runtime.h>
 #include <hip/hip_cooperative_groups.h>
 #include <cstdio>
@@ -329,7 +331,7 @@
 #define SBAR() __builtin_amdgcn_sched_barrier(0)
 #define ALAS __attribute__((address_space(3)))
 constexpr int SHM_V = 64 * 128 * 2, SHM_KMAX = 64 * (96 * 2 + 16);
-constexpr int L_V = 0, L_K = 2 * SHM_V, L_POS = L_K + 2 * SHM_KMAX, L_WS = L_POS + 2 * 64 * 4, L_END = L_WS + 8 * 64 * 4;
+constexpr int L_V = 0, L_K = 2 * SHM_V, L_POS = L_K + 2 * SHM_KMAX, L_WS = L_POS + 2 * 80 * 4, L_END = L_WS + 8 * 64 * 4;
 constexpr float THR = 8.f;
 __device__ __forceinline__ int v_st(int k, int c) { const int kk = (k & ~0xC) | ((k & 4) << 1) | ((k & 8) >> 1); return ((kk >> 3) * 4 + (c >> 5)) * 512 + ((kk & 7) * 32 + (c & 31)) * 2; }
 __device__ __forceinline__ int v_rd_base(int lane) { return ((lane & 3) << 3) | (((lane >> 2) & 3) << 6) | (((lane >> 4) & 1) << 5) | (((lane >> 5) & 1) << 8); }
@@ -337,66 +339,37 @@
 __device__ __forceinline__ int crow(int r, int hi) { return (r & 3) + 8 * (r >> 2) + 4 * hi; }
 __device__ __forceinline__ unsigned cvtpk(float lo, float hi) { unsigned r; asm volatile("v_cvt_pk_bf16_f32 %0, %1, %2" : "=v"(r) : "v"(lo), "v"(hi)); return r; }
 
-__device__ __forceinline__ void partialSM(f32x16& p0, f32x16& p1, float& m_reg, float& alpha) {
-    float pmax = p0[0];
-#pragma unroll
-    for (int r = 1; r < 16; ++r) pmax = fmaxf(pmax, p0[r]);
-#pragma unroll
-    for (int r = 0; r < 16; ++r) pmax = fmaxf(pmax, p1[r]);
-    { auto rr = __builtin_amdgcn_permlane32_swap(__float_as_uint(pmax), __float_as_uint(pmax), false, false);
-      pmax = fmaxf(__uint_as_float(rr[0]), __uint_as_float(rr[1])); }
-    float mn;
-    if (__builtin_expect(__all((pmax - m_reg) <= THR), 1)) { mn = m_reg; alpha = 1.f; }
-    else { mn = fmaxf(m_reg, pmax); alpha = __builtin_amdgcn_exp2f(m_reg - mn); m_reg = mn; }
-#pragma unroll
-    for (int r = 0; r < 16; ++r) { p0[r] -= mn; p1[r] -= mn; }
-#pragma unroll
-    for (int r = 0; r < 16; ++r) p0[r] = __builtin_amdgcn_exp2f(p0[r]);
-}
-__device__ __forceinline__ void finishSM(f32x16& p0, f32x16& p1, float alpha, float& l_reg, bf16x8& pa0, bf16x8& pa1, bf16x8& pa2, bf16x8& pa3) {
-#pragma unroll
-    for (int r = 0; r < 16; ++r) p1[r] = __builtin_amdgcn_exp2f(p1[r]);
-    float ps = 0;
-#pragma unroll
-    for (int r = 0; r < 16; ++r) ps += p0[r];
-#pragma unroll
-    for (int r = 0; r < 16; ++r) ps += p1[r];
-    { auto rr = __builtin_amdgcn_permlane32_swap(__float_as_uint(ps), __float_as_uint(ps), false, false);
-      ps = __uint_as_float(rr[0]) + __uint_as_float(rr[1]); }
-    l_reg = l_reg * alpha + ps;
-#define PK4(P, B_, OUT) do { unsigned a0 = cvtpk(P[B_+0], P[B_+1]), a1 = cvtpk(P[B_+2], P[B_+3]);                          \
-        unsigned b0 = cvtpk(P[B_+4], P[B_+5]), b1 = cvtpk(P[B_+6], P[B_+7]);                                             \
-        auto r0 = __builtin_amdgcn_permlane32_swap(a0, b0, false, false); auto r1 = __builtin_amdgcn_permlane32_swap(a1, b1, false, false); \
-        u32x4 w = {r0[0], r1[0], r0[1], r1[1]}; OUT = *reinterpret_cast<bf16x8*>(&w); } while (0)
-    PK4(p0, 0, pa0); PK4(p0, 8, pa1); PK4(p1, 0, pa2); PK4(p1, 8, pa3);
-#undef PK4
-}
 template <int DQK, bool ALIBI>
-__device__ __forceinline__ void qkt(f32x16& p0, f32x16& p1, const ALAS char* kb, const bf16x8* qr, bool act, const ALAS float* pk, float posq, float nslope, int hi) {
+__device__ __forceinline__ void qkt(f32x16& p0, f32x16& p1, const ALAS char* kb, const bf16x8* qr, const ALAS float* pk, float rowc, float m_reg, float qmin, const f32x16& negm, int hi) {
     constexpr int KP = DQK * 2 + 16;
-    if (!act) { const float NEG = -__builtin_inff();
-#pragma unroll
-        for (int r = 0; r < 16; ++r) { p0[r] = NEG; p1[r] = NEG; } return; }
     if (ALIBI) {
-#pragma unroll
-        for (int g = 0; g < 4; ++g) {
-            const f32x4 k0 = *(const ALAS f32x4*)(pk + 8 * g + 4 * hi), k1 = *(const ALAS f32x4*)(pk + 32 + 8 * g + 4 * hi);
-#pragma unroll
-            for (int i = 0; i < 4; ++i) { p0[4 * g + i] = fabsf(posq - k0[i]) * nslope; p1[4 * g + i] = fabsf(posq - k1[i]) * nslope; }
+        if (pk[64] <= qmin) {
+            const float base = rowc - m_reg;
+#pragma unroll
+            for (int g = 0; g < 4; ++g) {
+                const f32x4 k0 = *(const ALAS f32x4*)(pk + 8 * g + 4 * hi), k1 = *(const ALAS f32x4*)(pk + 32 + 8 * g + 4 * hi);
+#pragma unroll
+                for (int i = 0; i < 4; ++i) { p0[4 * g + i] = base + k0[i]; p1[4 * g + i] = base + k1[i]; }
+            }
+        } else {
+#pragma unroll
+            for (int g = 0; g < 4; ++g) {
+                const f32x4 k0 = *(const ALAS f32x4*)(pk + 8 * g + 4 * hi), k1 = *(const ALAS f32x4*)(pk + 32 + 8 * g + 4 * hi);
+#pragma unroll
+                for (int i = 0; i < 4; ++i) { p0[4 * g + i] = -fabsf(rowc + k0[i]) - m_reg; p1[4 * g + i] = -fabsf(rowc + k1[i]) - m_reg; }
+            }
         }
-    } else { p0 = f32x16{}; p1 = f32x16{}; }
+    }
 #pragma unroll
     for (int d0 = 0; d0 < DQK / 16; ++d0) {
         const bf16x8 b0 = *(const ALAS bf16x8*)(kb + d0 * 32);
         const bf16x8 b1 = *(const ALAS bf16x8*)(kb + 32 * KP + d0 * 32);
-        p0 = __builtin_amdgcn_mfma_f32_32x32x16_bf16(b0, qr[d0], p0, 0, 0, 0);
-        p1 = __builtin_amdgcn_mfma_f32_32x32x16_bf16(b1, qr[d0], p1, 0, 0, 0); }
-}
-template <int VB>
-__device__ __forceinline__ void pv_tile(f32x16* o, int vb0, bf16x8 pa0, bf16x8 pa1, bf16x8 pa2, bf16x8 pa3, bool act) {
-    if (!act) return;
-#define TRRD(dst, off) asm volatile("ds_read_b64_tr_b16 %0, %1 offset:%2" : "=&v"(dst) : "v"(vb0), "i"(off) : "memory")
-#define PV_D0(d0) do { s16x4 l0, l1, l2, l3, h0, h1, h2, h3; constexpr int b_ = VB * SHM_V + v_rd_off(d0, 0, 0); \
+        if (!ALIBI && d0 == 0) { p0 = __builtin_amdgcn_mfma_f32_32x32x16_bf16(b0, qr[0], negm, 0, 0, 0); p1 = __builtin_amdgcn_mfma_f32_32x32x16_bf16(b1, qr[0], negm, 0, 0, 0); }
+        else { p0 = __builtin_amdgcn_mfma_f32_32x32x16_bf16(b0, qr[d0], p0, 0, 0, 0); p1 = __builtin_amdgcn_mfma_f32_32x32x16_bf16(b1, qr[d0], p1, 0, 0, 0); } }
+}
+__device__ __forceinline__ void pv_tile(f32x16* o, int vb, bf16x8 pa0, bf16x8 pa1, bf16x8 pa2, bf16x8 pa3) {
+#define TRRD(dst, off) asm volatile("ds_read_b64_tr_b16 %0, %1 offset:%2" : "=&v"(dst) : "v"(vb), "i"(off) : "memory")
+#define PV_D0(d0) do { s16x4 l0, l1, l2, l3, h0, h1, h2, h3; constexpr int b_ = v_rd_off(d0, 0, 0); \
         TRRD(l0, b_); TRRD(h0, b_ + 2048); TRRD(l1, b_ + 4096); TRRD(h1, b_ + 6144); TRRD(l2, b_ + 8192); TRRD(h2, b_ + 10240); TRRD(l3, b_ + 12288); TRRD(h3, b_ + 14336); \
         asm volatile("s_waitcnt lgkmcnt(0)" ::: "memory"); SBAR();   \
         o[d0] = __builtin_amdgcn_mfma_f32_32x32x16_bf16(pa0, (bf16x8){l0[0], l0[1], l0[2], l0[3], h0[0], h0[1], h0[2], h0[3]}, o[d0], 0, 0, 0);   \
@@ -407,79 +380,104 @@
 #undef PV_D0
 #undef TRRD
 }
-__device__ __forceinline__ void alibi(f32x16& p0, f32x16& p1, const float* pk, float posq, float nslope, int hi) {
-#pragma unroll
-    for (int g = 0; g < 4; ++g) {
-        const f32x4 k0 = *(const f32x4*)(pk + 8 * g + 4 * hi), k1 = *(const f32x4*)(pk + 32 + 8 * g + 4 * hi);
-#pragma unroll
-        for (int i = 0; i < 4; ++i) { p0[4 * g + i] = fmaf(fabsf(posq - k0[i]), nslope, p0[4 * g + i]); p1[4 * g + i] = fmaf(fabsf(posq - k1[i]), nslope, p1[4 * g + i]); }
-    }
-}
-template <int DQK, bool ALIBI>
+template <int DQK, bool ALIBI, int VAR = 0>
 __device__ __forceinline__ void attn_pass(ALAS char* lds, const bf16_t* __restrict__ Qh, int ldq, const bf16_t* __restrict__ Kh, int ldk, const bf16_t* __restrict__ Vh, int ldv,
                                           const float* __restrict__ posf, int q0, float nslope, f32x16 (&o)[4]) {
     constexpr int ND = DQK / 16, CH = DQK / 8, KP = DQK * 2 + 16, SHM_K = 64 * KP;
     int tid_ = threadIdx.x; asm volatile("" : "+v"(tid_));
-    const int tid = tid_, wid = __builtin_amdgcn_readfirstlane(tid >> 6), lane = tid & 63, r32 = lane & 31, hi = lane >> 5;
-    const int NT = (q0 + 256) / 64, nact = q0 / 64 + (wid >> 1) + 1;
+    const int tid = tid_, wid = __builtin_amdgcn_readfirstlane(tid >> 6), lane = tid & 63, r32 = lane & 31, hi = lane >> 5, grp = wid >> 2;
+    const int NT = (q0 + 256) / 64, nact = q0 / 64 + (wid >> 1) + 1, kfirst = NT - nact;
     ALAS char* V_lds = lds + L_V; ALAS char* K_lds = lds + L_K; ALAS float* pos_lds = (ALAS float*)(lds + L_POS); ALAS float* ws = (ALAS float*)(lds + L_WS) + wid * 64; ALAS float* li_l = ws; ALAS float* al_l = ws + 32;
     bf16x8 qr[ND];
 #pragma unroll
     for (int d0 = 0; d0 < ND; ++d0) qr[d0] = *(const bf16x8*)(Qh + (size_t)(q0 + wid * 32 + r32) * ldq + d0 * 16 + hi * 8);
-    const float posq = ALIBI ? posf[q0 + wid * 32 + r32] : 0.f;
+    float rowc = 0.f, qmin = 0.f;
+    if (ALIBI) { const float pq = posf[q0 + wid * 32 + r32]; rowc = nslope * pq; qmin = pq;
+#pragma unroll
+        for (int off = 1; off < 32; off <<= 1) qmin = fminf(qmin, __shfl_xor(qmin, off)); }
     const int k0key = tid / CH, k0ch = tid - k0key * CH; const int i1 = tid + 512; const bool has1 = (CH == 12) && (tid < 256); const int k1key = i1 / CH, k1ch = i1 - k1key * CH;
     const int sr = tid >> 4, sc = (tid & 15) * 8, vst0 = v_st(sr, sc), vst1 = v_st(32 + sr, sc);
     const int vb0 = (int)(unsigned)(uintptr_t)V_lds + v_rd_base(lane);
     const ALAS char* kfr = K_lds + r32 * KP + hi * 16;
     bf16x8 st_k0, st_k1 = {}, st_v0, st_v1; float st_p = 0.f;
 #define VMW() asm volatile("s_waitcnt vmcnt(0)" ::: "memory")
-#define SLOAD(t) do { const int kb_ = (t) * 64; st_k0 = *(const bf16x8*)(Kh + (size_t)(kb_ + k0key) * ldk + k0ch * 8); if (CH == 12) { if (has1) st_k1 = *(const bf16x8*)(Kh + (size_t)(kb_ + k1key) * ldk + k1ch * 8); } \
-        st_v0 = *(const bf16x8*)(Vh + (size_t)(kb_ + sr) * ldv + sc); st_v1 = *(const bf16x8*)(Vh + (size_t)(kb_ + 32 + sr) * ldv + sc); if (ALIBI) { if (tid < 64) st_p = posf[kb_ + tid]; } } while (0)
-#define SWRITE(bf) do { *(ALAS bf16x8*)(K_lds + (bf) * SHM_K + k0key * KP + k0ch * 16) = st_k0; if (CH == 12) { if (has1) *(ALAS bf16x8*)(K_lds + (bf) * SHM_K + k1key * KP + k1ch * 16) = st_k1; } \
-        *(ALAS bf16x8*)(V_lds + (bf) * SHM_V + vst0) = st_v0; *(ALAS bf16x8*)(V_lds + (bf) * SHM_V + vst1) = st_v1; if (ALIBI) { if (tid < 64) pos_lds[(bf) * 64 + tid] = st_p; } } while (0)
-#define RESC(a) do { if (__any((a) < 1.f)) { if (hi == 0) al_l[r32] = (a); asm volatile("s_waitcnt lgkmcnt(0)" ::: "memory");              \
-                     _Pragma("unroll") for (int d_ = 0; d_ < 4; ++d_) _Pragma("unroll") for (int r = 0; r < 16; ++r) o[d_][r] *= al_l[crow(r, hi)]; } } while (0)
-#define ACT(t) ((t) < nact)
-    float m_reg = -1e30f, l_reg = 0.f;
+#define LBAR() asm volatile("s_waitcnt lgkmcnt(0)\n\ts_barrier" ::: "memory")
+#define TI(k) (NT - 1 - (k))
+#define SLOAD_K(t) do { const int kb_ = (t) * 64; st_k0 = *(const bf16x8*)(Kh + (size_t)(kb_ + k0key) * ldk + k0ch * 8); if (CH == 12) { if (has1) st_k1 = *(const bf16x8*)(Kh + (size_t)(kb_ + k1key) * ldk + k1ch * 8); } \
+        if (ALIBI) { if (tid < 64) st_p = posf[kb_ + tid]; } } while (0)
+#define SLOAD_V(t) do { const int kb_ = (t) * 64; st_v0 = *(const bf16x8*)(Vh + (size_t)(kb_ + sr) * ldv + sc); st_v1 = *(const bf16x8*)(Vh + (size_t)(kb_ + 32 + sr) * ldv + sc); } while (0)
+#define SWRITE_K(bf) do { *(ALAS bf16x8*)(K_lds + (bf) * SHM_K + k0key * KP + k0ch * 16) = st_k0; if (CH == 12) { if (has1) *(ALAS bf16x8*)(K_lds + (bf) * SHM_K + k1key * KP + k1ch * 16) = st_k1; } \
+        if (ALIBI) { if (tid < 64) { pos_lds[(bf) * 80 + tid] = -nslope * st_p; float mx = st_p; _Pragma("unroll") for (int off = 1; off < 64; off <<= 1) mx = fmaxf(mx, __shfl_xor(mx, off)); if (tid == 0) pos_lds[(bf) * 80 + 64] = mx; } } } while (0)
+#define SWRITE_V(bf) do { *(ALAS bf16x8*)(V_lds + (bf) * SHM_V + vst0) = st_v0; *(ALAS bf16x8*)(V_lds + (bf) * SHM_V + vst1) = st_v1; } while (0)
+    float m_reg = 0.f, l_reg = 0.f;
 #pragma unroll
     for (int d0 = 0; d0 < 4; ++d0) o[d0] = f32x16{};
-    f32x16 pA0, pA1, pB0, pB1; float alA, alB; bf16x8 pa0, pa1, pa2, pa3;
-    SLOAD(0); VMW(); SWRITE(0); __syncthreads();
-    SLOAD(1);
-    SBAR(); qkt<DQK, ALIBI>(pA0, pA1, kfr, qr, true, pos_lds, posq, nslope, hi);
-    partialSM(pA0, pA1, m_reg, alA);
-    VMW(); SWRITE(1); __syncthreads();
-#define HALF_STEP(PX0, PX1, alX, PY0, PY1, alY, t, KB, VB, SB) do {                                                      \
-        SBAR(); qkt<DQK, ALIBI>(PX0, PX1, kfr + (KB) * SHM_K, qr, ACT(t), pos_lds + (KB) * 64, posq, nslope, hi);              \
-        finishSM(PY0, PY1, alY, l_reg, pa0, pa1, pa2, pa3); SBAR();                                                      \
-        SLOAD((t) + 1); SBAR();                                                                                          \
-        pv_tile<VB>(o, vb0, pa0, pa1, pa2, pa3, ACT((t) - 1));                                                          \
-        partialSM(PX0, PX1, m_reg, alX);                                                                                 \
-        __syncthreads();                                                                                                 \
-        VMW(); SWRITE(SB);                                                                                               \
-        RESC(alX); __syncthreads(); } while (0)
-    for (int t = 1; t + 1 < NT; t += 2) {
-        HALF_STEP(pB0, pB1, alB, pA0, pA1, alA, t, 1, 0, 0);
-        HALF_STEP(pA0, pA1, alA, pB0, pB1, alB, t + 1, 0, 1, 1);
-    }
-    SBAR(); qkt<DQK, ALIBI>(pB0, pB1, kfr + SHM_K, qr, ACT(NT - 1), pos_lds + 64, posq, nslope, hi);
-    finishSM(pA0, pA1, alA, l_reg, pa0, pa1, pa2, pa3); SBAR();
-    pv_tile<0>(o, vb0, pa0, pa1, pa2, pa3, ACT(NT - 2));
-    partialSM(pB0, pB1, m_reg, alB); RESC(alB);
-    finishSM(pB0, pB1, alB, l_reg, pa0, pa1, pa2, pa3); SBAR();
-    pv_tile<1>(o, vb0, pa0, pa1, pa2, pa3, ACT(NT - 1));
+    f32x16 p0 = f32x16{}, p1 = f32x16{}, negm = f32x16{}; bf16x8 pa0 = {}, pa1 = {}, pa2 = {}, pa3 = {};
+#define MBLOCK(k) do { if (VAR == 2) break; SBAR(); \
+        if ((k) >= 1 && (k) - 1 >= kfirst) pv_tile(o, vb0 + (((k) - 1) & 1) * SHM_V, pa0, pa1, pa2, pa3); SBAR(); \
+        if ((k) < NT && (k) >= kfirst) qkt<DQK, ALIBI>(p0, p1, kfr + ((k) & 1) * SHM_K, qr, pos_lds + ((k) & 1) * 80, rowc, m_reg, qmin, negm, hi); SBAR(); } while (0)
+#define VBLOCK(k) do { if (VAR != 1 && (k) >= kfirst) { SBAR(); \
+        float pmax = fmaxf(fmaxf(p0[0], p0[1]), p1[0]); \
+        _Pragma("unroll") for (int r = 2; r < 16; r += 2) pmax = fmaxf(fmaxf(pmax, p0[r]), p0[r + 1]); \
+        _Pragma("unroll") for (int r = 1; r < 15; r += 2) pmax = fmaxf(fmaxf(pmax, p1[r]), p1[r + 1]); \
+        pmax = fmaxf(pmax, p1[15]); \
+        { auto rr = __builtin_amdgcn_permlane32_swap(__float_as_uint(pmax), __float_as_uint(pmax), false, false); pmax = fmaxf(__uint_as_float(rr[0]), __uint_as_float(rr[1])); } \
+        const bool first = (k) == kfirst; \
+        if (first || !__all(pmax <= THR)) { \
+            const float delta = first ? pmax : fmaxf(pmax, 0.f); m_reg += delta; \
+            _Pragma("unroll") for (int r = 0; r < 16; ++r) { p0[r] -= delta; p1[r] -= delta; } \
+            if (!ALIBI) { _Pragma("unroll") for (int r = 0; r < 16; ++r) negm[r] = -m_reg; } \
+            { const float alpha = first ? 1.0f : __builtin_amdgcn_exp2f(-delta); l_reg *= alpha; \
+                if (hi == 0) al_l[r32] = alpha; asm volatile("s_waitcnt lgkmcnt(0)" ::: "memory"); \
+                _Pragma("unroll") for (int d_ = 0; d_ < 4; ++d_) _Pragma("unroll") for (int r = 0; r < 16; ++r) o[d_][r] *= al_l[crow(r, hi)]; } } \
+        _Pragma("unroll") for (int r = 0; r < 16; ++r) { p0[r] = __builtin_amdgcn_exp2f(p0[r]); p1[r] = __builtin_amdgcn_exp2f(p1[r]); } \
+        float ps = 0.f; \
+        _Pragma("unroll") for (int r = 0; r < 16; ++r) ps += p0[r]; \
+        _Pragma("unroll") for (int r = 0; r < 16; ++r) ps += p1[r]; \
+        l_reg += ps; \
+        PK4(p0, 0, pa0); PK4(p0, 8, pa1); PK4(p1, 0, pa2); PK4(p1, 8, pa3); SBAR(); } } while (0)
+#define PK4(P, B_, OUT) do { unsigned a0 = cvtpk(P[B_+0], P[B_+1]), a1 = cvtpk(P[B_+2], P[B_+3]);                          \
+        unsigned b0 = cvtpk(P[B_+4], P[B_+5]), b1 = cvtpk(P[B_+6], P[B_+7]);                                             \
+        auto r0 = __builtin_amdgcn_permlane32_swap(a0, b0, false, false); auto r1 = __builtin_amdgcn_permlane32_swap(a1, b1, false, false); \
+        u32x4 w = {r0[0], r1[0], r0[1], r1[1]}; OUT = *reinterpret_cast<bf16x8*>(&w); } while (0)
+    SLOAD_K(TI(0)); VMW(); SWRITE_K(0); LBAR();
+#define STG_A(k) do { if (VAR == 3) break; if ((k) + 1 < NT) SLOAD_K(TI((k) + 1)); if ((k) < NT) SLOAD_V(TI(k)); } while (0)
+#define STG_B(k, KB) do { if (VAR != 3 && (k) < NT) { VMW(); if ((k) + 1 < NT) SWRITE_K(1 - (KB)); SWRITE_V(KB); } } while (0)
+    if (grp == 0) {
+        for (int k = 0; k <= NT; k += 2) {
+            STG_A(k); MBLOCK(k); LBAR();
+            STG_B(k, 0); if (k < NT) VBLOCK(k); LBAR();
+            if (k + 1 <= NT) {
+            STG_A(k + 1); MBLOCK(k + 1); LBAR();
+            STG_B(k + 1, 1); if (k + 1 < NT) VBLOCK(k + 1); LBAR(); }
+        }
+    } else {
+        for (int k = 0; k <= NT; k += 2) {
+            STG_A(k); if (k >= 1) VBLOCK(k - 1); LBAR();
+            STG_B(k, 0); MBLOCK(k); LBAR();
+            if (k + 1 <= NT) {
+            STG_A(k + 1); VBLOCK(k); LBAR();
+            STG_B(k + 1, 1); MBLOCK(k + 1); LBAR(); }
+        }
+    }
+#undef STG_A
+#undef STG_B
+    { auto rr = __builtin_amdgcn_permlane32_swap(__float_as_uint(l_reg), __float_as_uint(l_reg), false, false); l_reg = __uint_as_float(rr[0]) + __uint_as_float(rr[1]); }
     if (hi == 0) li_l[r32] = l_reg; asm volatile("s_waitcnt lgkmcnt(0)" ::: "memory");
 #pragma unroll
     for (int r = 0; r < 16; ++r) { const float rl = __builtin_amdgcn_rcpf(li_l[crow(r, hi)]);
 #pragma unroll
         for (int d0 = 0; d0 < 4; ++d0) o[d0][r] *= rl; }
-    __syncthreads();
-#undef HALF_STEP
-#undef ACT
-#undef RESC
-#undef SWRITE
-#undef SLOAD
+#undef PK4
+#undef VBLOCK
+#undef MBLOCK
+#undef SWRITE_V
+#undef SWRITE_K
+#undef SLOAD_V
+#undef SLOAD_K
+#undef TI
 #undef VMW
+#undef LBAR
 }
 __device__ __forceinline__ void store_o_bf16(const f32x16 (&o)[4], bf16_t* Ow  , int ldo, int r32, int hi) {
 #pragma unroll
@@ -505,6 +503,11 @@
 #ifndef ALIBI_ON
 #define ALIBI_ON true
 #endif
+#ifndef PROBE_VAR
+#define PROBE_VAR 0
+#endif
+#define ATT_CALL_D(...) do { if (PROBE_VAR == 0 || rep == 0) att::attn_pass<64, ALIBI_ON, 0>(__VA_ARGS__); else att::attn_pass<64, ALIBI_ON, PROBE_VAR>(__VA_ARGS__); } while (0)
+#define ATT_CALL_M(...) do { if (PROBE_VAR == 0 || rep == 0) att::attn_pass<96, false, 0>(__VA_ARGS__); else att::attn_pass<96, false, PROBE_VAR>(__VA_ARGS__); } while (0)
 #ifndef PHMASK
 #define PHMASK 0x1ff
 #endif
@@ -602,23 +605,104 @@
     return v;
 }
 
+#define XB_TMO      128
+#define XB_XCNT(j)  (256  + 64 * (j))
+#define XB_XSUB(j)  (1280 + 64 * (j))
+#define XB_XGEN(j)  (2304 + 64 * (j))
+#define XB_TOP      3328
+#define XB_TOPGEN   3392
+#define XCD_BAR_WORDS 3456
+#define XB_SPIN_CAP (1u << 18)
+
+__device__ __forceinline__ unsigned xb_ld(unsigned* p)              { return __hip_atomic_load(p, __ATOMIC_RELAXED, __HIP_MEMORY_SCOPE_AGENT); }
+__device__ __forceinline__ unsigned xb_add(unsigned* p, unsigned v) { return __hip_atomic_fetch_add(p, v, __ATOMIC_RELAXED, __HIP_MEMORY_SCOPE_AGENT); }
+__device__ __forceinline__ unsigned xb_xcc_id() { return (unsigned)__builtin_amdgcn_s_getreg((3 << 11) | 20) & 0xFu; }
+#define XB_SPIN(cond, bar) do { unsigned _sp = 0; while (cond) { __builtin_amdgcn_s_sleep(1); \
+    if ((++_sp & 255u) == 0u) { if (xb_ld(&(bar)[XB_TMO])) break; if (_sp > XB_SPIN_CAP) { atomicAdd(&(bar)[XB_TMO], 1u); break; } } } } while (0)
+
+struct XcdBarrier {
+    unsigned* bar; unsigned x;
+    volatile LAS unsigned* st;
+};
+
+__device__ __forceinline__ XcdBarrier xcd_barrier_post(unsigned* bar, volatile LAS unsigned* st) {
+    XcdBarrier b; b.bar = bar; b.x = xb_xcc_id(); b.st = st;
+    if (threadIdx.x == 0) (void)xb_add(&bar[XB_XCNT(b.x)], 1u);
+    return b;
+}
+__device__ __forceinline__ void xcd_barrier_complete(unsigned* bar, unsigned x, unsigned& nloc, unsigned& nx) {
+    const unsigned G = gridDim.x * gridDim.y * gridDim.z;
+    unsigned sum, cnt, mine, sp = 0u;
+    for (;;) {
+        sum = 0u; cnt = 0u; mine = 0u;
+#pragma unroll
+        for (unsigned j = 0; j < 16; ++j) { const unsigned c = xb_ld(&bar[XB_XCNT(j)]); sum += c; cnt += (c > 0u) ? 1u : 0u; mine = (j == x) ? c : mine; }
+        if (sum == G) break;
+        __builtin_amdgcn_s_sleep(1);
+        if ((++sp & 255u) == 0u) { if (xb_ld(&bar[XB_TMO])) break; if (sp > XB_SPIN_CAP) { atomicAdd(&bar[XB_TMO], 1u); break; } }
+    }
+    nloc = mine > 0u ? mine : 1u; nx = cnt > 0u ? cnt : 1u;
+}
+
+__device__ __forceinline__ void xcd_barrier(const XcdBarrier& b) {
+    asm volatile("s_waitcnt vmcnt(0)" ::: "memory");
+    __syncthreads();
+    if (threadIdx.x == 0) {
+        unsigned* bar = b.bar;
+        __builtin_amdgcn_s_waitcnt(0);
+        unsigned nloc = b.st[0], nx = b.st[1];
+        if (nloc == 0u) { xcd_barrier_complete(bar, b.x, nloc, nx); b.st[0] = nloc; b.st[1] = nx; }
+        const unsigned old = xb_add(&bar[XB_XSUB(b.x)], 1u);
+        const unsigned gen = old / nloc;
+        if (old + 1u == (gen + 1u) * nloc) {
+            __builtin_amdgcn_fence(__ATOMIC_RELEASE, "agent");
+            asm volatile("s_waitcnt vmcnt(0)" ::: "memory");
+            const unsigned og = xb_add(&bar[XB_TOP], 1u);
+            const unsigned tg = og / nx;
+            if (og + 1u == (tg + 1u) * nx) xb_add(&bar[XB_TOPGEN], 1u);
+            else XB_SPIN(xb_ld(&bar[XB_TOPGEN]) == tg, bar);
+            __builtin_amdgcn_fence(__ATOMIC_ACQUIRE, "agent");
+            xb_add(&bar[XB_XGEN(b.x)], 1u);
+            asm volatile("s_waitcnt vmcnt(0)" ::: "memory");
+        } else {
+            XB_SPIN(xb_ld(&bar[XB_XGEN(b.x)]) == gen, bar);
+            __builtin_amdgcn_fence(__ATOMIC_ACQUIRE, "agent");
+            asm volatile("s_waitcnt vmcnt(0)" ::: "memory");
+        }
+    }
+    __syncthreads();
+}
+
+constexpr int CW_BAR = 4096;
 __global__ void __launch_bounds__(NWAVES * 64, 2) mk_fwd(Args a) {
     extern __shared__ __attribute__((aligned(16))) unsigned char lds[];
     cg::grid_group grid = cg::this_grid();
     const int G = gridDim.x, NGW = G * NWAVES, NGT = G * NWAVES * 64;
     LAS unsigned char* ldsl = (LAS unsigned char*)lds;
     volatile LAS unsigned* MISC = (volatile LAS unsigned*)(ldsl + MISC_OFF);
-
-    for (int ph = a.ph_lo; ph < a.ph_hi; ++ph) {
+    if (threadIdx.x < 32) MISC[threadIdx.x] = 0u;
+    __syncthreads();
+
+#ifndef PROBE_SUB
+#define PROBE_SUB -1
+#endif
+    constexpr int NPROG = 1 + 9 * NLAYER + (PROBE_SUB >= 0 ? (PROBE_SUB >= 9 ? 1 : NLAYER) : 0);
+    for (int pi = 0; pi < NPROG; ++pi) {
+        int ph = pi, rep = 0;
+        if (PROBE_SUB >= 9) { if (pi >= 1) { ph = pi - 1; rep = pi == 1; } }
+        else if (PROBE_SUB >= 0) { constexpr int p0 = 1 + PROBE_SUB, p1 = 10 + PROBE_SUB;
+            if (pi <= p0) ph = pi; else if (pi == p0 + 1) { ph = p0; rep = 1; } else if (pi <= p1 + 1) ph = pi - 1; else if (pi == p1 + 2) { ph = p1; rep = 1; } else ph = pi - 2; }
         ArgP ap = (ArgP)__builtin_amdgcn_kernarg_segment_ptr(); asm volatile("" : "+s"(ap));
         unsigned char* ws = ap->ws;
         float* hres = ap->out;
         bf16* hb = (bf16*)(ws + WS_HB);
         float* posf = (float*)(ws + WS_POSF); float* cost = (float*)(ws + WS_COS); float* sint = (float*)(ws + WS_SIN); float* ssq = (float*)(ws + WS_SSQ);
         unsigned* qctr = (unsigned*)(ws + WS_CTL);
+        if (PROBE_SUB == 10 && pi == 1) { for (int e = 0; e < 10; ++e) { XcdBarrier xb_; xb_.bar = qctr + CW_BAR; xb_.x = xb_xcc_id(); xb_.st = MISC + 8; xcd_barrier(xb_); } continue; }
         if (ph == 0 && EN(0)) {
             int tid_ = threadIdx.x; asm volatile("" : "+v"(tid_)); const int tid = tid_, lane = tid & 63, wave = __builtin_amdgcn_readfirstlane(tid >> 6), gw = blockIdx.x * NWAVES + wave, gt = blockIdx.x * (NWAVES * 64) + tid; (void)gt; (void)gw; (void)lane;
-            if (blockIdx.x == 0 && tid < 2 * NLAYER) __hip_atomic_store(qctr + 64 * tid, 0u, __ATOMIC_RELAXED, __HIP_MEMORY_SCOPE_AGENT);
+            if (blockIdx.x == 0) { if (tid < 4 * NLAYER) __hip_atomic_store(qctr + 64 * tid, 0u, __ATOMIC_RELAXED, __HIP_MEMORY_SCOPE_AGENT);
+                for (int i = tid; i < XCD_BAR_WORDS; i += NWAVES * 64) __hip_atomic_store(qctr + CW_BAR + i, 0u, __ATOMIC_RELAXED, __HIP_MEMORY_SCOPE_AGENT); }
             convert_weights(ap, 0, ws, (LAS float*)(ldsl + wave * 16384), gw, NGW, lane);
             for (int m = gw; m < S; m += NGW) ln_row(ap->x + (size_t)m * DM, hres + (size_t)m * DM, hb + (size_t)m * DM, ap->ln_in_g, ap->ln_in_b, lane);
             for (int i = gt; i < S * 16; i += NGT) { const int s = i >> 4, j = i & 15; const float p = (float)ap->pos[s];
@@ -662,14 +746,14 @@
                 float lam; { const int lane = lane_id_v(); const float* dl = ap->diff_lambda + (size_t)l * 256;
                   lam = __expf(wave_sum(dl[lane] * dl[64 + lane])) - __expf(wave_sum(dl[128 + lane] * dl[192 + lane])) + lam_init; }
                 if (!ATT_NO_DIFF) for (;;) {
-                    if (threadIdx.x == 0) MISC[0] = __hip_atomic_fetch_add(qctr + 64 * (2 * l), 1u, __ATOMIC_RELAXED, __HIP_MEMORY_SCOPE_AGENT);
+                    if (threadIdx.x == 0) MISC[0] = __hip_atomic_fetch_add(qctr + 64 * (2 * l + 4 * rep), 1u, __ATOMIC_RELAXED, __HIP_MEMORY_SCOPE_AGENT);
                     __syncthreads(); const unsigned u = MISC[0]; __syncthreads();
                     if (u >= 384u) break;
                     const int qb = 63 - (int)(u / 6u), h = (int)(u % 6u), q0 = qb * 256;
                     att::f32x16 o[4];
                     const float nslope = -LOG2E * __builtin_amdgcn_exp2f(-8.0f * (float)(h + 1) / 6.0f);
                     for (int mp = 0; mp < 2; ++mp) {
-                        att::attn_pass<64, ALIBI_ON>((LAS char*)ldsl, (const bf16*)(ws + WS_AQ) + h * 128 + mp * 64, 768, (const bf16*)(ws + WS_AK) + h * 128 + mp * 64, 768, (const bf16*)(ws + WS_AV) + h * 128, 768, posf, q0, nslope, o);
+                        ATT_CALL_D((LAS char*)ldsl, (const bf16*)(ws + WS_AQ) + h * 128 + mp * 64, 768, (const bf16*)(ws + WS_AK) + h * 128 + mp * 64, 768, (const bf16*)(ws + WS_AV) + h * 128, 768, posf, q0, nslope, o);
                         const int ln2 = lane_id_v(), wv2 = __builtin_amdgcn_readfirstlane(threadIdx.x >> 6);
                         float* st = (float*)(ws + WS_STASH) + (((size_t)blockIdx.x * NWAVES + wv2) * 64 + ln2) * 64;
                         if (mp == 0) {
@@ -697,17 +781,17 @@
                         const float rs = 1.0f / sqrtf(ss * (1.0f / 128.0f) + RMS_EPS);
 #pragma unroll
                         for (int d0 = 0; d0 < 4; ++d0) o[d0][r] *= rs * gc[d0]; }
-                    att::store_o_bf16(o, hb + (size_t)(q0 + wv3 * 32) * DM + h * 128, DM, r32, hi);
+                    att::store_o_bf16(o, (rep ? (bf16*)(ws + WS_BH) : hb) + (size_t)(q0 + wv3 * 32) * DM + h * 128, DM, r32, hi);
                 }
                 if (!ATT_NO_MLA) for (;;) {
-                    if (threadIdx.x == 0) MISC[0] = __hip_atomic_fetch_add(qctr + 64 * (2 * l + 1), 1u, __ATOMIC_RELAXED, __HIP_MEMORY_SCOPE_AGENT);
+                    if (threadIdx.x == 0) MISC[0] = __hip_atomic_fetch_add(qctr + 64 * (2 * l + 1 + 4 * rep), 1u, __ATOMIC_RELAXED, __HIP_MEMORY_SCOPE_AGENT);
                     __syncthreads(); const unsigned u = MISC[0]; __syncthreads();
                     if (u >= 384u) break;
                     const int qb = 63 - (int)(u / 6u), h = (int)(u % 6u), q0 = qb * 256;
                     att::f32x16 o[4];
-                    att::attn_pass<96, false>((LAS char*)ldsl, (const bf16*)(ws + WS_QM) + h * 96, NUQ, (const bf16*)(ws + WS_KM) + h * 96, NUQ, (const bf16*)(ws + WS_VC) + h * 128, 768, posf, q0, 0.f, o);
+                    ATT_CALL_M((LAS char*)ldsl, (const bf16*)(ws + WS_QM) + h * 96, NUQ, (const bf16*)(ws + WS_KM) + h * 96, NUQ, (const bf16*)(ws + WS_VC) + h * 128, 768, posf, q0, 0.f, o);
                     const int ln3 = lane_id_v(), r32 = ln3 & 31, hi = ln3 >> 5, wv3 = __builtin_amdgcn_readfirstlane(threadIdx.x >> 6);
-                    att::store_o_bf16(o, hb + (size_t)(q0 + wv3 * 32) * DM + 1280 + h * 128, DM, r32, hi);
+                    att::store_o_bf16(o, (rep ? (bf16*)(ws + WS_BH) : hb) + (size_t)(q0 + wv3 * 32) * DM + 1280 + h * 128, DM, r32, hi);
                 }
             } else if (sub == 3 && EN(4)) {
                 pg8::Gemm g{hb, (const bf16*)(ws + WS_WO), S, DM, DM}; pg8::StaticOrder so; so.init(S, DM, G, (int)blockIdx.x);
@@ -738,7 +822,10 @@
                 pg8::gemm_phase<pg8::EpiResid, pg8::StaticOrder, true, true>(ldsl, g, so, E);
             }
         }
-        if (ph + 1 < a.ph_hi) grid.sync();
+        if (pi + 1 < NPROG) {
+            if (pi == 0) { grid.sync(); (void)xcd_barrier_post(qctr + CW_BAR, MISC + 8); }
+            else { XcdBarrier xb_; xb_.bar = qctr + CW_BAR; xb_.x = xb_xcc_id(); xb_.st = MISC + 8; xcd_barrier(xb_); }
+        }
     }
 }
 
```
